# Kernel tuning notes

Hardware: AMD Instinct MI355X
Metric: run time of the kernel (lower is better)

Reference implementation:

```python
"""Hybrid autoregressive decoder trunk: DEPTH post-norm (DeepNorm) layers.

Each layer:
  1. token-mixing sub-layer: ONE combined input projection of the (normalised) stream is
     partitioned into three parallel mixers plus three per-channel merge gates:
       A) short gated convolution  y = B * conv3(C * x_in)        (512 channels)
       B) chunked gated linear attention (GLA), 4 heads, low-rank forget gate
       C) multi-head latent attention (MLA), low-rank q / kv, decoupled rotary key
     each branch is mapped to D_MODEL by its row block of one branch projection,
     merged by sigmoid gates computed from the input, then one output projection;
     x <- LayerNorm(alpha * x + mix(x))
  2. hierarchical MoE: top-1 expert group, then top-2 experts inside the group,
     experts are SwiGLU MLPs;  x <- LayerNorm(alpha * x + moe(x))
  3. per-layer input embedding: x <- LayerNorm(alpha * x + sigmoid(x Wg + bg) * (p[i] Wp))

Inputs:  x (BATCH, SEQ, D_MODEL) f32, p (DEPTH, BATCH, SEQ, PLE_DIM) f32,
         positions (BATCH, SEQ) int32, per-layer weights stacked on a leading DEPTH axis.
Output:  (BATCH, SEQ, D_MODEL).
"""
import jax, jax.numpy as jnp
from jax import lax

D_MODEL = 1024
BATCH = 1
SEQ = 16384
DEPTH = 4

PLE_DIM = 256
SC_WIDTH = 512
SC_CONV = 3
GLA_HEADS = 4
GLA_DK = 64
GLA_DV = 128
GLA_GATE_RANK = 16
GLA_TAU = 16.0
GLA_CHUNK = 64
MLA_HEADS = 4
MLA_NOPE = 128
MLA_ROPE = 64
MLA_V = 128
MLA_Q_RANK = 256
MLA_KV_RANK = 128
ROPE_THETA = 10000.0
Q_BLOCK = 128
N_GROUPS = 8
EXPERTS_PER_GROUP = 8
N_EXPERTS = N_GROUPS * EXPERTS_PER_GROUP
TOP_K = 2
EXPERT_HIDDEN = 256
MOE_BLOCK = 128
DN_ALPHA = (2 * DEPTH) ** 0.25
DN_BETA = (8 * DEPTH) ** -0.25
LN_EPS = 1e-5
RMS_EPS = 1e-6

GLA_QK = GLA_HEADS * GLA_DK
GLA_VW = GLA_HEADS * GLA_DV
MLA_QK = MLA_NOPE + MLA_ROPE
MLA_VW = MLA_HEADS * MLA_V
IN_SPLIT_SIZES = (SC_WIDTH, SC_WIDTH, SC_WIDTH,
                  GLA_QK, GLA_QK, GLA_VW, GLA_GATE_RANK, GLA_VW,
                  MLA_Q_RANK, MLA_KV_RANK, MLA_ROPE,
                  D_MODEL, D_MODEL, D_MODEL)
IN_WIDTH = 3 * SC_WIDTH + 2 * GLA_QK + 2 * GLA_VW + GLA_GATE_RANK + MLA_Q_RANK + MLA_KV_RANK + MLA_ROPE + 3 * D_MODEL
BR_WIDTH = SC_WIDTH + GLA_VW + MLA_VW


def _split_points():
    pts, acc = [], 0
    for s in IN_SPLIT_SIZES[:-1]:
        acc += s
        pts.append(acc)
    return pts


def layer_norm(x, g, b):
    xf = x.astype(jnp.float32)
    mu = jnp.mean(xf, axis=-1, keepdims=True)
    xc = xf - mu
    var = jnp.mean(xc * xc, axis=-1, keepdims=True)
    return (xc * lax.rsqrt(var + LN_EPS) * g + b).astype(x.dtype)


def rms_norm(x, g):
    xf = x.astype(jnp.float32)
    return (xf * lax.rsqrt(jnp.mean(xf * xf, axis=-1, keepdims=True) + RMS_EPS) * g).astype(x.dtype)


def rope_tables(positions, dim):
    inv = 1.0 / (ROPE_THETA ** (jnp.arange(0, dim, 2, dtype=jnp.float32) / dim))
    ang = positions.astype(jnp.float32)[..., None] * inv
    return jnp.cos(ang), jnp.sin(ang)


def apply_rope(x, cos, sin):
    xf = x.astype(jnp.float32)
    x1, x2 = jnp.split(xf, 2, axis=-1)
    c, s = cos[:, :, None, :], sin[:, :, None, :]
    return jnp.concatenate([x1 * c - x2 * s, x1 * s + x2 * c], axis=-1).astype(x.dtype)


def short_gated_conv(b_gate, c_gate, xv, w_conv):
    u = c_gate * xv
    y = lax.conv_general_dilated(u, w_conv[:, None, :].astype(u.dtype), window_strides=(1,),
                                 padding=[(SC_CONV - 1, 0)],
                                 dimension_numbers=('NWC', 'WIO', 'NWC'),
                                 feature_group_count=u.shape[-1])
    return b_gate * y


def gla_chunked(q, k, v, log_a, r, norm_g):
    """Chunked GLA: S_t = diag(a_t) S_{t-1} + k_t^T v_t, o_t = q_t S_t.
    q, k, log_a: (B, S, GLA_QK); v, r: (B, S, GLA_VW). Returns (B, S, GLA_VW)."""
    B, S, _ = q.shape
    C, N, H = GLA_CHUNK, S // GLA_CHUNK, GLA_HEADS
    f32 = jnp.float32
    qf = q.astype(f32).reshape(B, N, C, H, GLA_DK) * (GLA_DK ** -0.5)
    kf = k.astype(f32).reshape(B, N, C, H, GLA_DK)
    vf = v.astype(f32).reshape(B, N, C, H, GLA_DV)
    g = log_a.astype(f32).reshape(B, N, C, H, GLA_DK)
    b = jnp.cumsum(g, axis=2)
    b_last = b[:, :, -1]
    q_e = qf * jnp.exp(b)
    k_e = kf * jnp.exp(-b)
    k_t = kf * jnp.exp(b_last[:, :, None] - b)
    causal = jnp.tril(jnp.ones((C, C), dtype=bool))
    a = jnp.einsum('bnihd,bnjhd->bnhij', q_e, k_e)
    a = jnp.where(causal, a, 0.0)
    o_intra = jnp.einsum('bnhij,bnjhe->bnihe', a, vf)
    kv = jnp.einsum('bnjhd,bnjhe->bnhde', k_t, vf)
    decay = jnp.exp(b_last)

    def step(state, inp):
        kv_n, d_n = inp
        return d_n[..., None] * state + kv_n, state

    _, s_prev = lax.scan(step, jnp.zeros((B, H, GLA_DK, GLA_DV), f32),
                         (jnp.moveaxis(kv, 1, 0), jnp.moveaxis(decay, 1, 0)))
    s_prev = jnp.moveaxis(s_prev, 0, 1)
    o_inter = jnp.einsum('bnihd,bnhde->bnihe', q_e, s_prev)
    o = (o_intra + o_inter).reshape(B, S, H, GLA_DV)
    o = rms_norm(o, norm_g) * jax.nn.silu(r.astype(f32).reshape(B, S, H, GLA_DV))
    return o.reshape(B, S, GLA_VW).astype(v.dtype)


def causal_block_attention(q, k, v):
    """Dense causal softmax attention swept over Q_BLOCK-query blocks.
    q, k: (B, S, H, Dqk), v: (B, S, H, Dv) -> (B, S, H, Dv)."""
    B, S, H, Dh = q.shape
    nqb = S // Q_BLOCK
    scale = Dh ** -0.5
    qb = jnp.moveaxis(q.reshape(B, nqb, Q_BLOCK, H, Dh), 1, 0)
    k_pos = jnp.arange(S)

    def one_block(args):
        q_blk, blk = args
        s = jnp.einsum('bqhd,bkhd->bhqk', q_blk, k, preferred_element_type=jnp.float32) * scale
        q_pos = blk * Q_BLOCK + jnp.arange(Q_BLOCK)
        s = jnp.where(k_pos[None, :] <= q_pos[:, None], s, -jnp.inf)
        pr = jax.nn.softmax(s, axis=-1)
        return jnp.einsum('bhqk,bkhd->bqhd', pr.astype(v.dtype), v)

    out = lax.map(one_block, (qb, jnp.arange(nqb)))
    return jnp.moveaxis(out, 0, 1).reshape(B, S, H, v.shape[-1])


def mla(c_q, c_kv, k_rope_raw, q_norm_g, kv_norm_g, w_uq, w_ukv, cos, sin):
    B, S, _ = c_q.shape
    H = MLA_HEADS
    q = (rms_norm(c_q, q_norm_g) @ w_uq).reshape(B, S, H, MLA_QK)
    q_nope, q_rope = q[..., :MLA_NOPE], q[..., MLA_NOPE:]
    kv = (rms_norm(c_kv, kv_norm_g) @ w_ukv).reshape(B, S, H, MLA_NOPE + MLA_V)
    k_nope, v = kv[..., :MLA_NOPE], kv[..., MLA_NOPE:]
    q_rope = apply_rope(q_rope, cos, sin)
    k_rope = apply_rope(k_rope_raw[:, :, None, :], cos, sin)
    q = jnp.concatenate([q_nope, q_rope], axis=-1)
    k = jnp.concatenate([k_nope, jnp.broadcast_to(k_rope, (B, S, H, MLA_ROPE))], axis=-1)
    return causal_block_attention(q, k, v).reshape(B, S, MLA_VW)


def hier_moe(x, w_grp, b_grp, w_exp, b_exp, w_gate, w_up, w_down):
    """Top-1 group then top-2 experts in that group; gate = p(group) * softmax(top-2 logits)."""
    B, S, D = x.shape
    T = B * S
    xt = x.reshape(T, D)
    grp_logits = (xt @ w_grp).astype(jnp.float32) + b_grp
    grp_prob = jax.nn.softmax(grp_logits, axis=-1)
    g_top = jnp.argmax(grp_logits, axis=-1)
    p_g = jnp.take_along_axis(grp_prob, g_top[:, None], axis=1)[:, 0]
    exp_logits = jnp.einsum('td,dge->tge', xt, w_exp).astype(jnp.float32) + b_exp
    sel = jnp.take_along_axis(exp_logits, g_top[:, None, None], axis=1)[:, 0]
    top_vals, top_idx = lax.top_k(sel, TOP_K)
    weights = p_g[:, None] * jax.nn.softmax(top_vals, axis=-1)
    expert_id = g_top[:, None] * EXPERTS_PER_GROUP + top_idx

    A = T * TOP_K
    flat_e = expert_id.reshape(A).astype(jnp.int32)
    order = jnp.argsort(flat_e)
    sorted_e = flat_e[order]
    counts = jnp.zeros((N_EXPERTS,), jnp.int32).at[flat_e].add(1)
    padded = (counts + MOE_BLOCK - 1) // MOE_BLOCK * MOE_BLOCK
    pad_end = jnp.cumsum(padded)
    pad_start = pad_end - padded
    start = jnp.cumsum(counts) - counts
    dest = pad_start[sorted_e] + jnp.arange(A, dtype=jnp.int32) - start[sorted_e]
    nb = -(-A // MOE_BLOCK) + N_EXPERTS
    row_token = jnp.full((nb * MOE_BLOCK,), T, jnp.int32).at[dest].set((order // TOP_K).astype(jnp.int32))
    block_expert = jnp.minimum(jnp.searchsorted(pad_end, jnp.arange(nb) * MOE_BLOCK, side='right'),
                               N_EXPERTS - 1)
    x_pad = jnp.concatenate([xt, jnp.zeros((1, D), xt.dtype)], axis=0)

    def run_block(args):
        tok, e = args
        xb = x_pad[tok]
        h = jax.nn.silu(xb @ w_gate[e]) * (xb @ w_up[e])
        return h @ w_down[e]

    y_rows = lax.map(run_block, (row_token.reshape(nb, MOE_BLOCK), block_expert))
    y_rows = y_rows.reshape(nb * MOE_BLOCK, D)
    y_assign = jnp.zeros((A, D), y_rows.dtype).at[order].set(y_rows[dest])
    y = jnp.sum(y_assign.reshape(T, TOP_K, D).astype(jnp.float32) * weights[..., None], axis=1)
    return y.reshape(B, S, D).astype(x.dtype)


def setup_inputs(seed: int = 0) -> dict:
    key = jax.random.key(seed)
    ks = iter(jax.random.split(key, 32))
    f32 = jnp.float32

    def nrm(shape, fan_in, scale=1.0):
        return jax.random.normal(next(ks), shape, f32) * (scale * fan_in ** -0.5)

    def gain(shape):
        return 1.0 + 0.02 * jax.random.normal(next(ks), shape, f32)

    def bias(shape):
        return 0.01 * jax.random.normal(next(ks), shape, f32)

    L = DEPTH
    return {
        "x": jax.random.normal(next(ks), (BATCH, SEQ, D_MODEL), f32),
        "p": jax.random.normal(next(ks), (DEPTH, BATCH, SEQ, PLE_DIM), f32),
        "positions": jnp.broadcast_to(jnp.arange(SEQ, dtype=jnp.int32)[None, :], (BATCH, SEQ)),
        "ln0_g": gain((D_MODEL,)),
        "ln0_b": bias((D_MODEL,)),
        "w_in": nrm((L, D_MODEL, IN_WIDTH), D_MODEL),
        "w_conv": nrm((L, SC_CONV, SC_WIDTH), SC_CONV),
        "w_gla_gate": nrm((L, GLA_GATE_RANK, GLA_QK), GLA_GATE_RANK),
        "b_gla_gate": bias((L, GLA_QK)),
        "gla_norm_g": gain((L, GLA_DV)),
        "mla_q_norm_g": gain((L, MLA_Q_RANK)),
        "mla_kv_norm_g": gain((L, MLA_KV_RANK)),
        "w_uq": nrm((L, MLA_Q_RANK, MLA_HEADS * MLA_QK), MLA_Q_RANK),
        "w_ukv": nrm((L, MLA_KV_RANK, MLA_HEADS * (MLA_NOPE + MLA_V)), MLA_KV_RANK),
        "w_br": nrm((L, BR_WIDTH, D_MODEL), SC_WIDTH, DN_BETA),
        "w_o": nrm((L, D_MODEL, D_MODEL), D_MODEL, DN_BETA),
        "ln1_g": gain((L, D_MODEL)),
        "ln1_b": bias((L, D_MODEL)),
        "w_grp": nrm((L, D_MODEL, N_GROUPS), D_MODEL),
        "b_grp": bias((L, N_GROUPS)),
        "w_exp": nrm((L, D_MODEL, N_GROUPS, EXPERTS_PER_GROUP), D_MODEL),
        "b_exp": bias((L, N_GROUPS, EXPERTS_PER_GROUP)),
        "w_gate": nrm((L, N_EXPERTS, D_MODEL, EXPERT_HIDDEN), D_MODEL),
        "w_up": nrm((L, N_EXPERTS, D_MODEL, EXPERT_HIDDEN), D_MODEL, DN_BETA),
        "w_down": nrm((L, N_EXPERTS, EXPERT_HIDDEN, D_MODEL), EXPERT_HIDDEN, DN_BETA),
        "ln2_g": gain((L, D_MODEL)),
        "ln2_b": bias((L, D_MODEL)),
        "w_ple_gate": nrm((L, D_MODEL, D_MODEL), D_MODEL),
        "b_ple_gate": bias((L, D_MODEL)),
        "w_ple_up": nrm((L, PLE_DIM, D_MODEL), PLE_DIM, DN_BETA),
        "ln3_g": gain((L, D_MODEL)),
        "ln3_b": bias((L, D_MODEL)),
    }


def reference(x, p, positions, ln0_g, ln0_b, w_in, w_conv, w_gla_gate, b_gla_gate, gla_norm_g,
              mla_q_norm_g, mla_kv_norm_g, w_uq, w_ukv, w_br, w_o, ln1_g, ln1_b,
              w_grp, b_grp, w_exp, b_exp, w_gate, w_up, w_down, ln2_g, ln2_b,
              w_ple_gate, b_ple_gate, w_ple_up, ln3_g, ln3_b):
    cos, sin = rope_tables(positions, MLA_ROPE)
    split_pts = _split_points()
    x = layer_norm(x, ln0_g, ln0_b)
    for i in range(DEPTH):
        h = x @ w_in[i]
        (a_b, a_c, a_x, gq, gk, gv, g_lr, g_r, c_q, c_kv, k_rope,
         gt_a, gt_b, gt_c) = jnp.split(h, split_pts, axis=-1)
        y_a = short_gated_conv(a_b, a_c, a_x, w_conv[i])
        log_a = jax.nn.log_sigmoid((g_lr @ w_gla_gate[i]).astype(jnp.float32) + b_gla_gate[i]) / GLA_TAU
        y_b = gla_chunked(gq, gk, gv, log_a, g_r, gla_norm_g[i])
        y_c = mla(c_q, c_kv, k_rope, mla_q_norm_g[i], mla_kv_norm_g[i],
                  w_uq[i], w_ukv[i], cos, sin)
        wb = w_br[i]
        merged = (jax.nn.sigmoid(gt_a) * (y_a @ wb[:SC_WIDTH])
                  + jax.nn.sigmoid(gt_b) * (y_b @ wb[SC_WIDTH:SC_WIDTH + GLA_VW])
                  + jax.nn.sigmoid(gt_c) * (y_c @ wb[SC_WIDTH + GLA_VW:]))
        x = layer_norm(DN_ALPHA * x + merged @ w_o[i], ln1_g[i], ln1_b[i])
        y_m = hier_moe(x, w_grp[i], b_grp[i], w_exp[i], b_exp[i], w_gate[i], w_up[i], w_down[i])
        x = layer_norm(DN_ALPHA * x + y_m, ln2_g[i], ln2_b[i])
        ple = jax.nn.sigmoid(x @ w_ple_gate[i] + b_ple_gate[i]) * (p[i] @ w_ple_up[i])
        x = layer_norm(DN_ALPHA * x + ple, ln3_g[i], ln3_b[i])
    return x
```

## Files before the change

### kernel.hip

```cpp
#include <hip/hip_runtime.h>
#include <hip/hip_bf16.h>
#include <stdint.h>

constexpr int T = 16384, D = 1024, DEPTH = 4, PLE = 256;
constexpr int NE = 64, EH = 256;
constexpr int INW = 6608;
constexpr int O_GV = 2048;
constexpr float DN_ALPHA = 1.681792830507429f;
constexpr int LCAP = 32768;
#define LAS __attribute__((address_space(3)))
typedef unsigned short bf16_t;
typedef short bf16x8 __attribute__((ext_vector_type(8)));
typedef float f32x4 __attribute__((ext_vector_type(4)));
typedef float f32x16 __attribute__((ext_vector_type(16)));
typedef unsigned u32x4 __attribute__((ext_vector_type(4)));
typedef unsigned u32x2 __attribute__((ext_vector_type(2)));
constexpr int NBLK = 256, NTHR = 512;
constexpr int STAGE_BYTES = 131072, LDS_BYTES = 147456 + 512, XBW_OFF = 147456 + 256;
constexpr int HW = 6144;
constexpr int H_AB = 0, H_AC = 512, H_AX = 1024, H_GQ = 1536, H_GK = 1792, H_GR = 2048, H_CQ = 2560, H_CKV = 2816, H_KR = 2944, H_GLR = 3008, H_GTA = 3072, H_GTB = 4096, H_GTC = 5120;

__device__ __forceinline__ unsigned cvt_pk_bf16(float lo, float hi) { unsigned r; asm volatile("v_cvt_pk_bf16_f32 %0, %1, %2" : "=v"(r) : "v"(lo), "v"(hi)); return r; }
constexpr int WTAB_OFF = 147456;
__device__ __forceinline__ int tid_now() {
    const unsigned hw = (unsigned)__builtin_amdgcn_s_getreg((5 << 11) | 4) & 63u;
    extern __shared__ __attribute__((aligned(16))) unsigned char smem_tid[];
    const int w = __builtin_amdgcn_readfirstlane(*(volatile LAS int*)((LAS unsigned char*)smem_tid + WTAB_OFF + 4 * hw));
    int l = (int)__builtin_amdgcn_mbcnt_hi(~0u, __builtin_amdgcn_mbcnt_lo(~0u, 0u));
    asm volatile("" : "+v"(l));
    return w * 64 + l; }
__device__ __forceinline__ void tid_setup() {
    const unsigned hw = (unsigned)__builtin_amdgcn_s_getreg((5 << 11) | 4) & 63u;
    extern __shared__ __attribute__((aligned(16))) unsigned char smem_tid[];
    if ((threadIdx.x & 63) == 0) *(volatile LAS int*)((LAS unsigned char*)smem_tid + WTAB_OFF + 4 * hw) = (int)(threadIdx.x >> 6);
    __syncthreads(); }
__device__ __forceinline__ int sgpr_now(int v) { asm volatile("" : "+s"(v)); return v; }
__device__ __forceinline__ float bf2f(bf16_t b) { return __uint_as_float(((unsigned)b) << 16); }
__device__ __forceinline__ float bflo(unsigned w) { return __uint_as_float(w << 16); }
__device__ __forceinline__ float bfhi(unsigned w) { return __uint_as_float(w & 0xffff0000u); }

namespace ge {
constexpr int BM = 256, BK = 64, HALF = 128, HTB = HALF * BK * 2;
__device__ __forceinline__ int lds_byte(int r, int c) { const int st = (r >> 4) * 2 + (c >> 5), rr = r & 15, cc = c & 31, ob = rr * 64 + cc * 2; return st * 1024 + (ob ^ (((ob >> 9) & 1) << 5)); }
__device__ __forceinline__ void stage_rc(int b, int& R, int& C) { const int st = b / 1024, sb = b % 1024, swz = sb ^ (((sb >> 9) & 1) << 5); R = (st >> 1) * 16 + swz / 64; C = (st & 1) * 32 + (swz % 64) / 2; }
__device__ __forceinline__ int perm32(int rho) { const int n = rho >> 4, i = rho & 15; return 8 * (i >> 2) + 4 * n + (i & 3); }
struct Unit { int pm, pn, g; };
typedef f32x4 Acc[2][2][4][2];

template <class Epi, class Sched, bool GATHER>
__device__ __forceinline__ void gemm_stream(LAS unsigned char* lds, const int K, const int lda, const int ldb, const Sched& S, const Epi& E) {
    const int tid = tid_now(), wid = __builtin_amdgcn_readfirstlane(tid >> 6), lane = tid & 63, wr = wid >> 2, wc = wid & 3, fr = lane & 15, fq = lane >> 4;
    const int nt = K / BK;
    Unit cur, nxt; int ui = 0;
    if (!S.next(0, cur)) return;
    unsigned voffA[2][2], nvoffA[2][2], voffB[2][2];
#pragma unroll
    for (int i = 0; i < 2; ++i) { int R, C; stage_rc(tid * 16 + i * 8192, R, C); const int Rb = (R & ~31) + perm32(R & 31);
        voffB[0][i] = (unsigned)(Rb * ldb + C) * 2u; voffB[1][i] = (unsigned)((Rb + 128) * ldb + C) * 2u;
        if constexpr (GATHER) { voffA[0][i] = (unsigned)(S.arow(cur, R) * lda + C) * 2u; voffA[1][i] = (unsigned)(S.arow(cur, R + 128) * lda + C) * 2u; }
        else { voffA[0][i] = (unsigned)(R * lda + C) * 2u; voffA[1][i] = (unsigned)((R + 128) * lda + C) * 2u; }
        nvoffA[0][i] = voffA[0][i]; nvoffA[1][i] = voffA[1][i]; }
    const size_t kstep = (size_t)(BK * 2);
    const unsigned ldsw = (unsigned)wid * 1024u;
    const int aoff = lds_byte(wr * 64 + fr, fq * 8), boff = lds_byte(wc * 32 + fr, fq * 8);
#define GE_SA(b, h) (((b) * 2 + (h)) * HTB)
#define GE_SB(b, h) ((4 + (b) * 2 + (h)) * HTB)
#define GE_STAGE(bufoff, gbase, voff) do { _Pragma("unroll") for (int _i = 0; _i < 2; ++_i) \
        __builtin_amdgcn_global_load_lds((const unsigned*)((const char*)(gbase) + (voff)[_i]), (LAS unsigned*)(lds + (bufoff) + ldsw + _i * 8192), 16, 0, 0); } while (0)
#define GE_LDA(dst, b, h) do { _Pragma("unroll") for (int m = 0; m < 4; ++m) _Pragma("unroll") for (int k = 0; k < 2; ++k) dst[m][k] = *(const LAS bf16x8*)(lds + GE_SA(b, h) + aoff + m * 2048 + k * 1024); } while (0)
#define GE_LDB(dst, b, h) do { _Pragma("unroll") for (int n = 0; n < 2; ++n) _Pragma("unroll") for (int k = 0; k < 2; ++k) dst[n][k] = *(const LAS bf16x8*)(lds + GE_SB(b, h) + boff + n * 2048 + k * 1024); } while (0)
#define GE_MMA(ai, bj, At, Bt) do { __builtin_amdgcn_s_setprio(1); _Pragma("unroll") for (int m = 0; m < 4; ++m) _Pragma("unroll") for (int n = 0; n < 2; ++n) _Pragma("unroll") for (int k = 0; k < 2; ++k) \
        acc[ai][bj][m][n] = __builtin_amdgcn_mfma_f32_16x16x32_bf16(Bt[n][k], At[m][k], acc[ai][bj][m][n], 0, 0, 0); __builtin_amdgcn_s_setprio(0); } while (0)
#define GE_WAIT_V(n) asm volatile("s_waitcnt vmcnt(" #n ")" ::: "memory")
#define GE_WAIT_L(n) asm volatile("s_waitcnt lgkmcnt(" #n ")" ::: "memory")
#define GE_BAR __builtin_amdgcn_s_barrier()
#define GE_SCHED __builtin_amdgcn_sched_barrier(0)
    Acc acc;
#pragma unroll
    for (int a = 0; a < 2; ++a)
#pragma unroll
        for (int b = 0; b < 2; ++b)
#pragma unroll
            for (int m = 0; m < 4; ++m)
#pragma unroll
                for (int n = 0; n < 2; ++n) acc[a][b][m][n] = (f32x4){0.f, 0.f, 0.f, 0.f};
    bf16x8 At[4][2], B0[2][2], B1[2][2];
    const char* cA = S.aptr(cur); const char* cB = S.bptr(cur);
    GE_STAGE(GE_SB(0, 0), cB, voffB[0]); GE_STAGE(GE_SA(0, 0), cA, voffA[0]); GE_STAGE(GE_SB(0, 1), cB, voffB[1]); GE_STAGE(GE_SA(0, 1), cA, voffA[1]);
    if (wr == 1) GE_BAR;
    GE_WAIT_V(4); GE_BAR;
    GE_STAGE(GE_SB(1, 0), cB + kstep, voffB[0]); GE_STAGE(GE_SA(1, 0), cA + kstep, voffA[0]); GE_STAGE(GE_SB(1, 1), cB + kstep, voffB[1]);
    GE_WAIT_V(6); GE_BAR;
    for (;;) {
        const bool has_next = S.next(ui + 1, nxt);
        const char* nA = has_next ? S.aptr(nxt) : cA; const char* nB = has_next ? S.bptr(nxt) : cB;
#pragma unroll 1
        for (int t = 0; t < nt; t += 2) {
            const bool last = (t == nt - 2);
            const char* a1 = cA + (size_t)(t + 1) * kstep;
            const char* a2 = last ? nA : cA + (size_t)(t + 2) * kstep; const char* b2 = last ? nB : cB + (size_t)(t + 2) * kstep;
            const char* a3 = a2 + kstep; const char* b3 = b2 + kstep;
            if constexpr (GATHER) { if (last && has_next) {
#pragma unroll
                for (int i = 0; i < 2; ++i) { int R, C; stage_rc(tid * 16 + i * 8192, R, C);
                    nvoffA[0][i] = (unsigned)(S.arow(nxt, R) * lda + C) * 2u; nvoffA[1][i] = (unsigned)(S.arow(nxt, R + 128) * lda + C) * 2u; } } }
            unsigned va2[2][2];
#pragma unroll
            for (int h = 0; h < 2; ++h)
#pragma unroll
                for (int i = 0; i < 2; ++i) va2[h][i] = (GATHER && last) ? nvoffA[h][i] : voffA[h][i];
            GE_LDB(B0, 0, 0); GE_SCHED; GE_LDA(At, 0, 0); GE_STAGE(GE_SA(1, 1), a1, voffA[1]);
            GE_WAIT_L(8); GE_BAR; GE_WAIT_L(0); GE_MMA(0, 0, At, B0); GE_BAR; GE_SCHED;
            GE_LDB(B1, 0, 1); GE_STAGE(GE_SB(0, 0), b2, voffB[0]);
            GE_BAR; GE_WAIT_L(0); GE_MMA(0, 1, At, B1); GE_BAR;
            GE_LDA(At, 0, 1); GE_STAGE(GE_SA(0, 0), a2, va2[0]);
            GE_BAR; GE_WAIT_L(0); GE_MMA(1, 0, At, B0); GE_BAR; GE_SCHED;
            GE_STAGE(GE_SB(0, 1), b2, voffB[1]);
            GE_WAIT_V(6); GE_BAR; GE_MMA(1, 1, At, B1); GE_BAR;
            GE_LDB(B0, 1, 0); GE_SCHED; GE_LDA(At, 1, 0); GE_STAGE(GE_SA(0, 1), a2, va2[1]);
            GE_WAIT_L(8); GE_BAR; GE_WAIT_L(0); GE_MMA(0, 0, At, B0); GE_BAR; GE_SCHED;
            GE_LDB(B1, 1, 1); GE_STAGE(GE_SB(1, 0), b3, voffB[0]);
            GE_BAR; GE_WAIT_L(0); GE_MMA(0, 1, At, B1); GE_BAR;
            GE_LDA(At, 1, 1); GE_STAGE(GE_SA(1, 0), a3, va2[0]);
            GE_BAR; GE_WAIT_L(0); GE_MMA(1, 0, At, B0); GE_BAR; GE_SCHED;
            GE_STAGE(GE_SB(1, 1), b3, voffB[1]);
            GE_WAIT_V(6); GE_BAR; GE_MMA(1, 1, At, B1); GE_BAR;
        }
        { int tz = tid; asm volatile("" : "+v"(tz));
          const int wid2 = tz >> 6, lane2 = tz & 63; E(acc, cur, wid2 >> 2, wid2 & 3, lane2 & 15, lane2 >> 4); }
        if (!has_next) break;
#pragma unroll
        for (int a = 0; a < 2; ++a)
#pragma unroll
            for (int b = 0; b < 2; ++b)
#pragma unroll
                for (int m = 0; m < 4; ++m)
#pragma unroll
                    for (int n = 0; n < 2; ++n) acc[a][b][m][n] = (f32x4){0.f, 0.f, 0.f, 0.f};
        cur = nxt; cA = nA; cB = nB; ++ui;
        if (GATHER) {
#pragma unroll
            for (int h = 0; h < 2; ++h)
#pragma unroll
                for (int i = 0; i < 2; ++i) voffA[h][i] = nvoffA[h][i]; }
    }
    GE_WAIT_V(0);
    if (wr == 0) GE_BAR;
    GE_BAR;
#undef GE_SA
#undef GE_SB
#undef GE_STAGE
#undef GE_LDA
#undef GE_LDB
#undef GE_MMA
#undef GE_WAIT_V
#undef GE_WAIT_L
#undef GE_BAR
#undef GE_SCHED
}
__device__ __forceinline__ void tile_order(int L, int nM, int nN, int& pm, int& pn) {
    const int nwg = nM * nN; int wgid = L;
    { const int q = nwg / 8, r = nwg % 8, xcd = wgid % 8, off = wgid / 8; wgid = (xcd < r ? xcd * (q + 1) : r * (q + 1) + (xcd - r) * q) + off; }
    const int nig = 8 * nN, gid = wgid / nig, fm = gid * 8, gsz = (nM - fm) < 8 ? (nM - fm) : 8;
    pm = fm + ((wgid % nig) % gsz); pn = (wgid % nig) / gsz;
}
}
struct MapInMain { __device__ __forceinline__ int operator()(int s) const {
    if (s < 2048) return s;
    if (s < 2560) return 2576 + (s - 2048);
    if (s < 2816) return 3088 + (s - 2560);
    if (s < 2944) return 3344 + (s - 2816);
    if (s < 3008) return 3472 + (s - 2944);
    if (s < 3024) return 2560 + (s - 3008);
    if (s < 3072) return -1;
    return 3536 + (s - 3072); } };
struct MapOff { int off; __device__ __forceinline__ int operator()(int s) const { return off + s; } };struct MegaP {
    const float* w_in; bf16_t* Wb_in; bf16_t* Wb_gv; const bf16_t* Xb; bf16_t* Hp; bf16_t* GVt; float* ssq_q; float* ssq_kv;
};
struct SchedIn {
    const char* Xb; const char* Wm; const char* Wg; int c, G, gv;
    __device__ __forceinline__ bool next(int i, ge::Unit& u) const {
        const int L = i * G + c;
        if (gv) { if (L >= 128) return false; u.g = 0; u.pm = L >> 1; u.pn = 8 + (L & 1); return true; }
        if (L >= 1536) return false;
        if (L < 1408) { u.g = 0; ge::tile_order(L, 64, 22, u.pm, u.pn); if (u.pn >= 8) u.pn += 2; } else { u.g = 1; const int l = L - 1408; u.pm = l & 1; u.pn = l >> 1; }
        return true; }
    __device__ __forceinline__ const char* aptr(const ge::Unit& u) const { return u.g == 0 ? Xb + (size_t)u.pm * 256 * D * 2 : Wg + (size_t)u.pm * 256 * D * 2; }
    __device__ __forceinline__ const char* bptr(const ge::Unit& u) const { return u.g == 0 ? Wm + (size_t)u.pn * 256 * D * 2 : Xb + (size_t)u.pn * 256 * D * 2; }
};
template <int GV> struct EpiIn {
    bf16_t* Hp; bf16_t* GVt; float* ssq_q; float* ssq_kv;
    __device__ __forceinline__ void operator()(const ge::Acc& acc, const ge::Unit& u, int wr, int wc, int fr, int fq) const {
        if (GV == 0 || (GV == 2 && u.g == 0)) {
            const int row0 = u.pm * 256 + wr * 64 + fr, col0 = u.pn * 256 + wc * 32 + 8 * fq;
            const bool sg = u.pn >= 12;
#pragma unroll
            for (int ai = 0; ai < 2; ++ai)
#pragma unroll
                for (int m = 0; m < 4; ++m) { const int row = row0 + ai * 128 + m * 16; bf16_t* rp = Hp + (size_t)row * HW + col0;
                    float sq0 = 0.f, sq1 = 0.f;
#pragma unroll
                    for (int bj = 0; bj < 2; ++bj) { f32x4 v0 = acc[ai][bj][m][0], v1 = acc[ai][bj][m][1];
                        if (sg) {
#pragma unroll
                            for (int j = 0; j < 4; ++j) { v0[j] = 1.f / (1.f + __expf(-v0[j])); v1[j] = 1.f / (1.f + __expf(-v1[j])); } }
                        const float s = v0[0] * v0[0] + v0[1] * v0[1] + v0[2] * v0[2] + v0[3] * v0[3] + v1[0] * v1[0] + v1[1] * v1[1] + v1[2] * v1[2] + v1[3] * v1[3];
                        if (bj == 0) sq0 = s; else sq1 = s;
                        u32x4 o = {cvt_pk_bf16(v0[0], v0[1]), cvt_pk_bf16(v0[2], v0[3]), cvt_pk_bf16(v1[0], v1[1]), cvt_pk_bf16(v1[2], v1[3])};
                        *(u32x4*)(rp + bj * 128) = o; }
                    if (u.pn == 10 || u.pn == 11) {
                        float s = (u.pn == 10) ? (sq0 + sq1) : sq0;
                        s += __shfl_xor(s, 16); s += __shfl_xor(s, 32);
                        if (fq == 0) { float* dst = (u.pn == 10 ? ssq_q : ssq_kv); dst[(size_t)wc * T + row] = s; } } }
        } else {
#pragma unroll
            for (int ai = 0; ai < 2; ++ai)
#pragma unroll
                for (int m = 0; m < 4; ++m) { const int r = u.pm * 256 + ai * 128 + wr * 64 + m * 16 + fr, h = r >> 7, e = r & 127;
#pragma unroll
                    for (int bj = 0; bj < 2; ++bj) { const int t0 = u.pn * 256 + bj * 128 + wc * 32 + 8 * fq;
                        const int chunk = t0 >> 6, p0 = (t0 & 48) + ((t0 & 8) >> 1);
                        bf16_t* base = GVt + ((size_t)(chunk * 4 + h) * 128 + e) * 64;
                        const f32x4 v0 = acc[ai][bj][m][0], v1 = acc[ai][bj][m][1];
                        u32x2 o0 = {cvt_pk_bf16(v0[0], v0[1]), cvt_pk_bf16(v0[2], v0[3])}, o1 = {cvt_pk_bf16(v1[0], v1[1]), cvt_pk_bf16(v1[2], v1[3])};
                        *(u32x2*)(base + p0) = o0; *(u32x2*)(base + p0 + 8) = o1; } }
        }
    }
};
constexpr float QSCALE = 0.07216878364870322f * 1.4426950408889634f;
struct MapQ { __device__ __forceinline__ int operator()(int s) const {
    if (s < 512) return (s >> 7) * 192 + (s & 127);
    const int s2 = s - 512, bj = s2 >> 7, w = s2 & 127; return (w >> 5) * 192 + 128 + bj * 32 + (w & 31); } };
struct MapKV { int voff; __device__ __forceinline__ int operator()(int s) const { return (s >> 7) * 256 + voff + (s & 127); } };

struct MlaP {
    const float* w_uq; const float* w_ukv; const float* qn_g; const float* kvn_g;
    bf16_t* Wb_uq; bf16_t* Wb_uk; bf16_t* Wb_uv;
    const bf16_t* Hp; const float* ssq_q; const float* ssq_kv; const float* cs; const float* sn;
    bf16_t* Qb; bf16_t* KnImg; bf16_t* VtImg; bf16_t* KrImg; float* Opart; float* MLpart; float* Yc;
};
__device__ __forceinline__ float rstd4(const float* ssq, int row, float invw) {
    const float s = (ssq[row] + ssq[T + row]) + (ssq[2 * T + row] + ssq[3 * T + row]); return rsqrtf(s * invw + 1e-6f); }

template <int mode> struct SchedMla { const char* A; const char* B; int c, G;
    __device__ __forceinline__ bool next(int i, ge::Unit& u) const {
        const int L = i * G + c; u.g = mode;
        if (mode == 0) { if (L >= 192) return false; u.pm = L / 3; u.pn = L % 3; }
        else if (mode == 1) { if (L >= 128) return false; u.pm = L >> 1; u.pn = L & 1; }
        else { if (L >= 128) return false; u.pm = L & 1; u.pn = L >> 1; }
        return true; }
    __device__ __forceinline__ const char* aptr(const ge::Unit& u) const { return mode == 2 ? A + (size_t)u.pm * 256 * 256 * 2 : A + (size_t)u.pm * 256 * HW * 2; }
    __device__ __forceinline__ const char* bptr(const ge::Unit& u) const { return mode == 2 ? B + (size_t)u.pn * 256 * HW * 2 : B + (size_t)u.pn * 256 * 256 * 2; }
};
template <int MODE> struct EpiMla { MlaP p;
    __device__ __forceinline__ void operator()(const ge::Acc& acc, const ge::Unit& u, int wr, int wc, int fr, int fq) const {
        if constexpr (MODE == 0) {
#pragma unroll
            for (int ai = 0; ai < 2; ++ai)
#pragma unroll
                for (int m = 0; m < 4; ++m) { asm volatile("" ::: "memory"); const int t = u.pm * 256 + ai * 128 + wr * 64 + m * 16 + fr; const float rs = rstd4(p.ssq_q, t, 1.f / 256.f) * QSCALE;
                    if (u.pn < 2) {
#pragma unroll
                        for (int bj = 0; bj < 2; ++bj) { const int c0 = u.pn * 256 + bj * 128 + wc * 32 + 8 * fq, head = c0 >> 7, dim = c0 & 127;
                            const f32x4 v0 = acc[ai][bj][m][0] * rs, v1 = acc[ai][bj][m][1] * rs;
                            u32x4 o = {cvt_pk_bf16(v0[0], v0[1]), cvt_pk_bf16(v0[2], v0[3]), cvt_pk_bf16(v1[0], v1[1]), cvt_pk_bf16(v1[2], v1[3])};
                            *(u32x4*)(p.Qb + (size_t)t * 768 + head * 192 + dim) = o; }
                    } else { const int head = wc, i0 = 8 * fq;
                        float o1[8], o2[8];
#pragma unroll
                        for (int n = 0; n < 2; ++n) { const f32x4 c4 = *(const f32x4*)(p.cs + (size_t)t * 32 + i0 + 4 * n), s4 = *(const f32x4*)(p.sn + (size_t)t * 32 + i0 + 4 * n);
#pragma unroll
                            for (int j = 0; j < 4; ++j) { const float x1 = acc[ai][0][m][n][j] * rs, x2 = acc[ai][1][m][n][j] * rs; o1[4 * n + j] = x1 * c4[j] - x2 * s4[j]; o2[4 * n + j] = x1 * s4[j] + x2 * c4[j]; } }
                        u32x4 a = {cvt_pk_bf16(o1[0], o1[1]), cvt_pk_bf16(o1[2], o1[3]), cvt_pk_bf16(o1[4], o1[5]), cvt_pk_bf16(o1[6], o1[7])};
                        u32x4 b = {cvt_pk_bf16(o2[0], o2[1]), cvt_pk_bf16(o2[2], o2[3]), cvt_pk_bf16(o2[4], o2[5]), cvt_pk_bf16(o2[6], o2[7])};
                        *(u32x4*)(p.Qb + (size_t)t * 768 + head * 192 + 128 + i0) = a; *(u32x4*)(p.Qb + (size_t)t * 768 + head * 192 + 160 + i0) = b; } }
        } else if constexpr (MODE == 1) {
#pragma unroll
            for (int ai = 0; ai < 2; ++ai)
#pragma unroll
                for (int m = 0; m < 4; ++m) { asm volatile("" ::: "memory"); const int t = u.pm * 256 + ai * 128 + wr * 64 + m * 16 + fr; const float rs = rstd4(p.ssq_kv, t, 1.f / 128.f);
                    const int tile = t >> 6, key = t & 63;
#pragma unroll
                    for (int bj = 0; bj < 2; ++bj) { const int c0 = u.pn * 256 + bj * 128 + wc * 32 + 8 * fq, head = c0 >> 7, chunk = (c0 & 127) >> 3;
                        const f32x4 v0 = acc[ai][bj][m][0] * rs, v1 = acc[ai][bj][m][1] * rs;
                        u32x4 o = {cvt_pk_bf16(v0[0], v0[1]), cvt_pk_bf16(v0[2], v0[3]), cvt_pk_bf16(v1[0], v1[1]), cvt_pk_bf16(v1[2], v1[3])};
                        *(u32x4*)((char*)p.KnImg + ((size_t)(head * 256 + tile) * 16384) + key * 256 + ((chunk ^ (key & 15)) << 4)) = o; } }
        } else {
#pragma unroll
            for (int bj = 0; bj < 2; ++bj) { const int t0 = u.pn * 256 + bj * 128 + wc * 32 + 8 * fq;
                float rs[8];
#pragma unroll
                for (int j = 0; j < 8; ++j) rs[j] = rstd4(p.ssq_kv, t0 + j, 1.f / 128.f);
                const int tile = t0 >> 6, p0 = (t0 & 48) + ((t0 & 8) >> 1);
#pragma unroll
                for (int ai = 0; ai < 2; ++ai)
#pragma unroll
                    for (int m = 0; m < 4; ++m) { asm volatile("" ::: "memory"); const int r = u.pm * 256 + ai * 128 + wr * 64 + m * 16 + fr, head = r >> 7, d = r & 127;
                        char* base = (char*)p.VtImg + ((size_t)(head * 256 + tile) * 16384) + d * 128;
                        const f32x4 v0 = acc[ai][bj][m][0], v1 = acc[ai][bj][m][1];
                        u32x2 o0 = {cvt_pk_bf16(v0[0] * rs[0], v0[1] * rs[1]), cvt_pk_bf16(v0[2] * rs[2], v0[3] * rs[3])};
                        u32x2 o1 = {cvt_pk_bf16(v1[0] * rs[4], v1[1] * rs[5]), cvt_pk_bf16(v1[2] * rs[6], v1[3] * rs[7])};
                        const int sw = (d >> 1) & 7, pa = p0, pb = p0 + 8;
                        *(u32x2*)(base + (((pa >> 3) ^ sw) << 4) + (pa & 7) * 2) = o0;
                        *(u32x2*)(base + (((pb >> 3) ^ sw) << 4) + (pb & 7) * 2) = o1; } }
        }
    }
};
__device__ __forceinline__ void kr_phase(const MlaP& p, int gtid, int gthreads) {
    for (int idx = gtid; idx < T * 4; idx += gthreads) { const int t = idx >> 2, c = idx & 3, i0 = 8 * c;
        const u32x4 a = *(const u32x4*)(p.Hp + (size_t)t * HW + H_KR + i0), b = *(const u32x4*)(p.Hp + (size_t)t * HW + H_KR + 32 + i0);
        float o1[8], o2[8];
#pragma unroll
        for (int n = 0; n < 2; ++n) { const f32x4 c4 = *(const f32x4*)(p.cs + (size_t)t * 32 + i0 + 4 * n), s4 = *(const f32x4*)(p.sn + (size_t)t * 32 + i0 + 4 * n);
#pragma unroll
            for (int j = 0; j < 4; ++j) { const int e = 4 * n + j; const unsigned wa = a[e >> 1], wb = b[e >> 1];
                const float x1 = (e & 1) ? bfhi(wa) : bflo(wa), x2 = (e & 1) ? bfhi(wb) : bflo(wb);
                o1[e] = x1 * c4[j] - x2 * s4[j]; o2[e] = x1 * s4[j] + x2 * c4[j]; } }
        u32x4 oa = {cvt_pk_bf16(o1[0], o1[1]), cvt_pk_bf16(o1[2], o1[3]), cvt_pk_bf16(o1[4], o1[5]), cvt_pk_bf16(o1[6], o1[7])};
        u32x4 ob = {cvt_pk_bf16(o2[0], o2[1]), cvt_pk_bf16(o2[2], o2[3]), cvt_pk_bf16(o2[4], o2[5]), cvt_pk_bf16(o2[6], o2[7])};
        const int tile = t >> 6, key = t & 63, sw = (key >> 1) & 7;
        char* base = (char*)p.KrImg + (size_t)tile * 8192 + key * 128;
        *(u32x4*)(base + ((c ^ sw) << 4)) = oa; *(u32x4*)(base + (((c + 4) ^ sw) << 4)) = ob; }
}
constexpr int ATT_STEPS = 130;
__device__ __forceinline__ void attn_item(LAS unsigned char* lds, const MlaP& p, int head, int b, int j0, int j1, int slot) {
    const int tid = tid_now(), wid = __builtin_amdgcn_readfirstlane(tid >> 6), lane = tid & 63, q = lane & 31, hh = lane >> 5;
    const int trow = b * 256 + wid * 32 + q;
    bf16x8 qf[12];
    { const bf16_t* qp = p.Qb + (size_t)trow * 768 + head * 192 + 8 * hh;
#pragma unroll
      for (int s = 0; s < 12; ++s) qf[s] = *(const bf16x8*)(qp + 16 * s); }
    f32x16 O[4];
#pragma unroll
    for (int d = 0; d < 4; ++d)
#pragma unroll
        for (int r = 0; r < 16; ++r) O[d][r] = 0.f;
    float m_run = -1e30f, l_run = 0.f;
    const char* knb = (const char*)p.KnImg + (size_t)head * 256 * 16384; const char* vtb = (const char*)p.VtImg + (size_t)head * 256 * 16384; const char* krb = (const char*)p.KrImg;
    const unsigned lo = (unsigned)lane * 16u;
#define AT_ISSUE(j, bi) do { const unsigned _bo = (unsigned)(bi) * 40960u; \
        __builtin_amdgcn_global_load_lds((const unsigned*)(knb + (size_t)(j) * 16384 + (wid * 2) * 1024 + lo), (LAS unsigned*)(lds + _bo + (wid * 2) * 1024), 16, 0, 0); \
        __builtin_amdgcn_global_load_lds((const unsigned*)(knb + (size_t)(j) * 16384 + (wid * 2 + 1) * 1024 + lo), (LAS unsigned*)(lds + _bo + (wid * 2 + 1) * 1024), 16, 0, 0); \
        __builtin_amdgcn_global_load_lds((const unsigned*)(krb + (size_t)(j) * 8192 + wid * 1024 + lo), (LAS unsigned*)(lds + _bo + 16384 + wid * 1024), 16, 0, 0); \
        __builtin_amdgcn_global_load_lds((const unsigned*)(vtb + (size_t)(j) * 16384 + (wid * 2) * 1024 + lo), (LAS unsigned*)(lds + _bo + 24576 + (wid * 2) * 1024), 16, 0, 0); \
        __builtin_amdgcn_global_load_lds((const unsigned*)(vtb + (size_t)(j) * 16384 + (wid * 2 + 1) * 1024 + lo), (LAS unsigned*)(lds + _bo + 24576 + (wid * 2 + 1) * 1024), 16, 0, 0); } while (0)
    const int kn_off0 = q * 256, kn_sw = q & 15, kr_off0 = q * 128, kr_sw = (q >> 1) & 7;
    const int vt_sw = (q >> 1) & 7;
    AT_ISSUE(j0, 0);
    for (int j = j0; j < j1; ++j) {
        const int cur = (j - j0) & 1;
        if (j + 1 < j1) { AT_ISSUE(j + 1, cur ^ 1); asm volatile("s_waitcnt vmcnt(5)" ::: "memory"); }
        else { asm volatile("s_waitcnt vmcnt(0)" ::: "memory"); }
        __builtin_amdgcn_s_barrier(); asm volatile("" ::: "memory");
        const int jj = j - 4 * b;
        if (!(jj >= 0 && 64 * jj > 32 * wid + 31)) {
            LAS unsigned char* bb = lds + cur * 40960;
            f32x16 S0, S1;
#pragma unroll
            for (int r = 0; r < 16; ++r) { S0[r] = 0.f; S1[r] = 0.f; }
#pragma unroll
            for (int s = 0; s < 8; ++s) {
                const bf16x8 k0 = *(const LAS bf16x8*)(bb + kn_off0 + (((2 * s + hh) ^ kn_sw) << 4));
                const bf16x8 k1 = *(const LAS bf16x8*)(bb + 8192 + kn_off0 + (((2 * s + hh) ^ kn_sw) << 4));
                S0 = __builtin_amdgcn_mfma_f32_32x32x16_bf16(k0, qf[s], S0, 0, 0, 0);
                S1 = __builtin_amdgcn_mfma_f32_32x32x16_bf16(k1, qf[s], S1, 0, 0, 0); }
#pragma unroll
            for (int s = 0; s < 4; ++s) {
                const bf16x8 k0 = *(const LAS bf16x8*)(bb + 16384 + kr_off0 + (((2 * s + hh) ^ kr_sw) << 4));
                const bf16x8 k1 = *(const LAS bf16x8*)(bb + 16384 + 4096 + kr_off0 + (((2 * s + hh) ^ kr_sw) << 4));
                S0 = __builtin_amdgcn_mfma_f32_32x32x16_bf16(k0, qf[8 + s], S0, 0, 0, 0);
                S1 = __builtin_amdgcn_mfma_f32_32x32x16_bf16(k1, qf[8 + s], S1, 0, 0, 0); }
            if (jj >= 0) {
                const int dq = wid * 32 + q - 64 * jj - 4 * hh;
                const float NEG = -__builtin_inff();
#pragma unroll
                for (int r = 0; r < 16; ++r) { const int c = (r & 3) + 8 * (r >> 2);
                    if (c > dq) S0[r] = NEG;
                    if (c + 32 > dq) S1[r] = NEG; } }
            float mx = S0[0];
#pragma unroll
            for (int r = 1; r < 16; ++r) mx = fmaxf(mx, S0[r]);
#pragma unroll
            for (int r = 0; r < 16; ++r) mx = fmaxf(mx, S1[r]);
            { auto rr = __builtin_amdgcn_permlane32_swap(__float_as_uint(mx), __float_as_uint(mx), false, false); mx = fmaxf(__uint_as_float(rr[0]), __uint_as_float(rr[1])); }
            const float mn = fmaxf(m_run, mx), alpha = __builtin_amdgcn_exp2f(m_run - mn);
            m_run = mn;
            float sum = 0.f;
#pragma unroll
            for (int r = 0; r < 16; ++r) { S0[r] = __builtin_amdgcn_exp2f(S0[r] - mn); S1[r] = __builtin_amdgcn_exp2f(S1[r] - mn); sum += S0[r] + S1[r]; }
            l_run = l_run * alpha + sum;
            bf16x8 pf[4];
#pragma unroll
            for (int h2 = 0; h2 < 2; ++h2) {
                u32x4 a = {cvt_pk_bf16(S0[8 * h2 + 0], S0[8 * h2 + 1]), cvt_pk_bf16(S0[8 * h2 + 2], S0[8 * h2 + 3]), cvt_pk_bf16(S0[8 * h2 + 4], S0[8 * h2 + 5]), cvt_pk_bf16(S0[8 * h2 + 6], S0[8 * h2 + 7])};
                u32x4 c = {cvt_pk_bf16(S1[8 * h2 + 0], S1[8 * h2 + 1]), cvt_pk_bf16(S1[8 * h2 + 2], S1[8 * h2 + 3]), cvt_pk_bf16(S1[8 * h2 + 4], S1[8 * h2 + 5]), cvt_pk_bf16(S1[8 * h2 + 6], S1[8 * h2 + 7])};
                pf[h2] = *(bf16x8*)&a; pf[2 + h2] = *(bf16x8*)&c; }
#pragma unroll
            for (int d = 0; d < 4; ++d) {
#pragma unroll
                for (int r = 0; r < 16; ++r) O[d][r] *= alpha;
#pragma unroll
                for (int s2 = 0; s2 < 4; ++s2) {
                    const bf16x8 vf = *(const LAS bf16x8*)(bb + 24576 + (d * 32 + q) * 128 + (((2 * s2 + hh) ^ vt_sw) << 4));
                    O[d] = __builtin_amdgcn_mfma_f32_32x32x16_bf16(vf, pf[s2], O[d], 0, 0, 0); } }
        }
        asm volatile("" ::: "memory"); __builtin_amdgcn_s_barrier(); asm volatile("" ::: "memory");
    }
#undef AT_ISSUE
    { auto rr = __builtin_amdgcn_permlane32_swap(__float_as_uint(l_run), __float_as_uint(l_run), false, false); l_run = __uint_as_float(rr[0]) + __uint_as_float(rr[1]); }
    float* op = p.Opart + ((size_t)slot * 256 + wid * 32 + q) * 128 + 4 * hh;
#pragma unroll
    for (int d = 0; d < 4; ++d)
#pragma unroll
        for (int g = 0; g < 4; ++g) { f32x4 v = {O[d][4 * g], O[d][4 * g + 1], O[d][4 * g + 2], O[d][4 * g + 3]}; *(f32x4*)(op + d * 32 + g * 8) = v; }
    if (hh == 0) { float* ml = p.MLpart + ((size_t)slot * 256 + wid * 32 + q) * 2; ml[0] = m_run; ml[1] = l_run; }
}
__device__ __forceinline__ void attn_phase(LAS unsigned char* lds, const MlaP& p, int c) {
    int L = ATT_STEPS * c; const int Lend = L + ATT_STEPS;
    while (L < Lend) {
        const int head = L / 8320, rem = L - head * 8320;
        int b = (int)((sqrtf(1.f + 2.f * (float)rem) - 1.f) * 0.5f);
        while (2 * b * (b + 1) > rem) --b;
        while (2 * (b + 1) * (b + 2) <= rem) ++b;
        const int j0 = rem - 2 * b * (b + 1), nt = 4 * (b + 1);
        const int j1 = min(nt, j0 + (Lend - L));
        attn_item(lds, p, head, b, j0, j1, head * 64 + b + c);
        L += j1 - j0;
    }
}
struct GlaP {
    const bf16_t* Hp; const bf16_t* GVt; const float* wg; const float* bg; const float* ng; const float* wconv;
    bf16_t* QE; float* OI; float* kvT; float* decay; bf16_t* spT; bf16_t* Yab; bf16_t* Ybb; bf16_t* Ycb;
    const float* Opart; const float* MLpart;
};
__device__ __forceinline__ int pos16(int i) { return (i & 48) | ((i & 4) << 1) | ((i & 8) >> 1) | (i & 3); }
__device__ __forceinline__ void gla_g1(LAS unsigned char* lds, const GlaP& p, int c, int G) {
    const int tid = tid_now(), wid = __builtin_amdgcn_readfirstlane(tid >> 6), lane = tid & 63, l31 = lane & 31, hh = lane >> 5;
    LAS float* bsm = (LAS float*)lds; LAS float* gtot = (LAS float*)(lds + 17408); LAS float* blast = (LAS float*)(lds + 19456);
    LAS unsigned char* qeL = lds + 20480; LAS unsigned char* keL = lds + 28672; LAS unsigned char* ktL = lds + 36864;
    const int eb = wid & 3, hb = wid >> 2;
    for (int u = c; u < 1024; u += G) {
        const int n = u >> 2, h = u & 3;
        bf16x8 vf[4];
        { const bf16_t* vp = p.GVt + ((size_t)u * 128 + eb * 32 + l31) * 64 + 8 * hh;
#pragma unroll
          for (int s4 = 0; s4 < 4; ++s4) vf[s4] = *(const bf16x8*)(vp + 16 * s4); }
        { const int d = tid & 63, g = tid >> 6;
          float w[16];
#pragma unroll
          for (int r = 0; r < 16; ++r) w[r] = p.wg[r * 256 + h * 64 + d];
          const float bias = p.bg[h * 64 + d];
          float cs[8]; float run = 0.f;
#pragma unroll
          for (int k = 0; k < 8; ++k) { const int i = 8 * g + k;
              const u32x4 g0 = *(const u32x4*)(p.Hp + (size_t)(64 * n + i) * HW + H_GLR), g1 = *(const u32x4*)(p.Hp + (size_t)(64 * n + i) * HW + H_GLR + 8);
              float la = bias;
#pragma unroll
              for (int r = 0; r < 4; ++r) { la += bflo(g0[r]) * w[2 * r] + bfhi(g0[r]) * w[2 * r + 1]; la += bflo(g1[r]) * w[8 + 2 * r] + bfhi(g1[r]) * w[8 + 2 * r + 1]; }
              const float ls = (fminf(la, 0.f) - log1pf(expf(-fabsf(la)))) * (1.f / 16.f);
              run += ls; cs[k] = run; }
          gtot[g * 64 + d] = run;
          __syncthreads();
          float pre = 0.f, tot = 0.f;
#pragma unroll
          for (int gg = 0; gg < 8; ++gg) { const float v = gtot[gg * 64 + d]; tot += v; if (gg < g) pre += v; }
#pragma unroll
          for (int k = 0; k < 8; ++k) bsm[(8 * g + k) * 68 + d] = pre + cs[k];
          if (g == 0) { blast[d] = tot; p.decay[(size_t)u * 64 + d] = expf(tot); } }
        __syncthreads();
        { const int i = tid >> 3, cc = tid & 7, d0 = 8 * cc; const size_t t = (size_t)64 * n + i;
          const u32x4 qv = *(const u32x4*)(p.Hp + t * HW + H_GQ + h * 64 + d0), kv = *(const u32x4*)(p.Hp + t * HW + H_GK + h * 64 + d0);
          float b[8], bl[8];
          { const f32x4 b0 = *(const LAS f32x4*)(bsm + i * 68 + d0), b1 = *(const LAS f32x4*)(bsm + i * 68 + d0 + 4), l0 = *(const LAS f32x4*)(blast + d0), l1 = *(const LAS f32x4*)(blast + d0 + 4);
#pragma unroll
            for (int j = 0; j < 4; ++j) { b[j] = b0[j]; b[4 + j] = b1[j]; bl[j] = l0[j]; bl[4 + j] = l1[j]; } }
          float qe[8], ke[8], kt[8];
#pragma unroll
          for (int j = 0; j < 8; ++j) { const float qq = (j & 1) ? bfhi(qv[j >> 1]) : bflo(qv[j >> 1]), kk = (j & 1) ? bfhi(kv[j >> 1]) : bflo(kv[j >> 1]);
              qe[j] = qq * 0.125f * expf(b[j]); ke[j] = kk * expf(-b[j]); kt[j] = kk * expf(bl[j] - b[j]); }
          const u32x4 qo = {cvt_pk_bf16(qe[0], qe[1]), cvt_pk_bf16(qe[2], qe[3]), cvt_pk_bf16(qe[4], qe[5]), cvt_pk_bf16(qe[6], qe[7])};
          const u32x4 ko = {cvt_pk_bf16(ke[0], ke[1]), cvt_pk_bf16(ke[2], ke[3]), cvt_pk_bf16(ke[4], ke[5]), cvt_pk_bf16(ke[6], ke[7])};
          const int sw = (i >> 1) & 7;
          *(LAS u32x4*)(qeL + i * 128 + ((cc ^ sw) << 4)) = qo; *(LAS u32x4*)(keL + i * 128 + ((cc ^ sw) << 4)) = ko;
          *(u32x4*)(p.QE + t * 256 + h * 64 + d0) = qo;
          const int pi = pos16(i);
#pragma unroll
          for (int j = 0; j < 8; ++j) { const int d = d0 + j; const unsigned pk = cvt_pk_bf16(kt[j], 0.f);
              *(LAS unsigned short*)(ktL + d * 128 + (((pi >> 3) ^ ((d >> 1) & 7)) << 4) + (pi & 7) * 2) = (unsigned short)pk; } }
        __syncthreads();
        { f32x16 OT, KV;
#pragma unroll
          for (int r = 0; r < 16; ++r) { OT[r] = 0.f; KV[r] = 0.f; }
          const int sw = (l31 >> 1) & 7;
#pragma unroll
          for (int jb = 0; jb < 2; ++jb) {
              if (jb <= hb) {
                  f32x16 Sc;
#pragma unroll
                  for (int r = 0; r < 16; ++r) Sc[r] = 0.f;
#pragma unroll
                  for (int s = 0; s < 4; ++s) {
                      const bf16x8 ka = *(const LAS bf16x8*)(keL + (32 * jb + l31) * 128 + (((2 * s + hh) ^ sw) << 4));
                      const bf16x8 qb = *(const LAS bf16x8*)(qeL + (32 * hb + l31) * 128 + (((2 * s + hh) ^ sw) << 4));
                      Sc = __builtin_amdgcn_mfma_f32_32x32x16_bf16(ka, qb, Sc, 0, 0, 0); }
                  if (jb == hb) {
#pragma unroll
                      for (int r = 0; r < 16; ++r) { const int j = (r & 3) + 8 * (r >> 2) + 4 * hh; if (j > l31) Sc[r] = 0.f; } }
#pragma unroll
                  for (int h2 = 0; h2 < 2; ++h2) {
                      u32x4 a = {cvt_pk_bf16(Sc[8 * h2 + 0], Sc[8 * h2 + 1]), cvt_pk_bf16(Sc[8 * h2 + 2], Sc[8 * h2 + 3]), cvt_pk_bf16(Sc[8 * h2 + 4], Sc[8 * h2 + 5]), cvt_pk_bf16(Sc[8 * h2 + 6], Sc[8 * h2 + 7])};
                      OT = __builtin_amdgcn_mfma_f32_32x32x16_bf16(vf[2 * jb + h2], *(bf16x8*)&a, OT, 0, 0, 0); } } }
#pragma unroll
          for (int s4 = 0; s4 < 4; ++s4) {
              const bf16x8 kb = *(const LAS bf16x8*)(ktL + (32 * hb + l31) * 128 + (((2 * s4 + hh) ^ sw) << 4));
              KV = __builtin_amdgcn_mfma_f32_32x32x16_bf16(vf[s4], kb, KV, 0, 0, 0); }
          float* oi = p.OI + ((size_t)u * 8 + wid) * 1024 + lane;
#pragma unroll
          for (int r = 0; r < 16; ++r) oi[r * 64] = OT[r];
          float* kp = p.kvT + (size_t)u * 8192 + 32 * hb + l31;
#pragma unroll
          for (int r = 0; r < 16; ++r) { const int e = 32 * eb + (r & 3) + 8 * (r >> 2) + 4 * hh; kp[e * 64] = KV[r]; } }
        __syncthreads();
    }
}
__device__ __forceinline__ void gla_g2(const GlaP& p, int c) {
    if (tid_now() >= 128) return;
    const int idx = c * 128 + tid_now(), h = idx >> 13, ed = idx & 8191, d = idx & 63;
    float st = 0.f;
    for (int n0 = 0; n0 < 256; n0 += 8) {
        float kv[8], dc[8];
#pragma unroll
        for (int k = 0; k < 8; ++k) { const size_t u = (size_t)(n0 + k) * 4 + h; kv[k] = p.kvT[u * 8192 + ed]; dc[k] = p.decay[u * 64 + d]; }
#pragma unroll
        for (int k = 0; k < 8; ++k) { const size_t u = (size_t)(n0 + k) * 4 + h; p.spT[u * 8192 + ed] = (bf16_t)(cvt_pk_bf16(st, 0.f) & 0xffffu); st = fmaf(dc[k], st, kv[k]); }
    }
}
__device__ __forceinline__ void gla_g3(LAS unsigned char* lds, const GlaP& p, int c, int G) {
    const int tid = tid_now(), wid = __builtin_amdgcn_readfirstlane(tid >> 6), lane = tid & 63, l31 = lane & 31, hh = lane >> 5;
    LAS float* red = (LAS float*)lds;
    const int eb = wid & 3, ib = wid >> 2;
    for (int u = c; u < 1024; u += G) {
        const int n = u >> 2, h = u & 3;
        f32x16 O;
        { const float* oi = p.OI + ((size_t)u * 8 + wid) * 1024 + lane;
#pragma unroll
          for (int r = 0; r < 16; ++r) O[r] = oi[r * 64]; }
        const size_t t = (size_t)64 * n + 32 * ib + l31;
        { const bf16_t* sp = p.spT + ((size_t)u * 128 + 32 * eb + l31) * 64 + 8 * hh; const bf16_t* qp = p.QE + t * 256 + h * 64 + 8 * hh;
#pragma unroll
          for (int s = 0; s < 4; ++s) { const bf16x8 a = *(const bf16x8*)(sp + 16 * s), b = *(const bf16x8*)(qp + 16 * s); O = __builtin_amdgcn_mfma_f32_32x32x16_bf16(a, b, O, 0, 0, 0); } }
        float ss = 0.f;
#pragma unroll
        for (int r = 0; r < 16; ++r) ss += O[r] * O[r];
        { auto rr = __builtin_amdgcn_permlane32_swap(__float_as_uint(ss), __float_as_uint(ss), false, false); ss = __uint_as_float(rr[0]) + __uint_as_float(rr[1]); }
        __syncthreads();
        if (hh == 0) red[eb * 64 + 32 * ib + l31] = ss;
        __syncthreads();
        const int ti = 32 * ib + l31;
        const float tot = (red[ti] + red[64 + ti]) + (red[128 + ti] + red[192 + ti]);
        const float rs = rsqrtf(tot * (1.f / 128.f) + 1e-6f);
#pragma unroll
        for (int g = 0; g < 4; ++g) { const int e0 = 32 * eb + 8 * g + 4 * hh;
            const u32x2 rv = *(const u32x2*)(p.Hp + t * HW + H_GR + h * 128 + e0); const f32x4 gn = *(const f32x4*)(p.ng + e0);
            float y[4];
#pragma unroll
            for (int j = 0; j < 4; ++j) { const float r_ = (j & 1) ? bfhi(rv[j >> 1]) : bflo(rv[j >> 1]); y[j] = O[4 * g + j] * rs * gn[j] * (r_ / (1.f + __expf(-r_))); }
            u32x2 o = {cvt_pk_bf16(y[0], y[1]), cvt_pk_bf16(y[2], y[3])};
            *(u32x2*)(p.Ybb + t * 512 + h * 128 + e0) = o; }
    }
}
__device__ __forceinline__ void conv_phase(const GlaP& p, int gtid, int gthreads) {
    for (int idx = gtid; idx < T * 64; idx += gthreads) { const int t = idx >> 6, c0 = (idx & 63) * 8;
        float y[8];
#pragma unroll
        for (int j = 0; j < 8; ++j) y[j] = 0.f;
#pragma unroll
        for (int k = 0; k < 3; ++k) { const int tt = t - 2 + k; if (tt >= 0) {
            const u32x4 a = *(const u32x4*)(p.Hp + (size_t)tt * HW + H_AC + c0), x = *(const u32x4*)(p.Hp + (size_t)tt * HW + H_AX + c0);
            const f32x4 w0 = *(const f32x4*)(p.wconv + k * 512 + c0), w1 = *(const f32x4*)(p.wconv + k * 512 + c0 + 4);
#pragma unroll
            for (int j = 0; j < 4; ++j) { y[2 * j] += (j < 2 ? w0[2 * j] : w1[2 * j - 4]) * (bflo(a[j]) * bflo(x[j])); y[2 * j + 1] += (j < 2 ? w0[2 * j + 1] : w1[2 * j - 3]) * (bfhi(a[j]) * bfhi(x[j])); } } }
        const u32x4 b = *(const u32x4*)(p.Hp + (size_t)t * HW + H_AB + c0);
        u32x4 o;
#pragma unroll
        for (int j = 0; j < 4; ++j) o[j] = cvt_pk_bf16(bflo(b[j]) * y[2 * j], bfhi(b[j]) * y[2 * j + 1]);
        *(u32x4*)(p.Yab + (size_t)t * 512 + c0) = o; }
}
__device__ __forceinline__ void attn_combine_bf16(const GlaP& p, int gtid, int gthreads) {
    for (int idx = gtid; idx < 256 * 256 * 32; idx += gthreads) {
        const int dq = idx & 31, row = (idx >> 5) & 255, g = idx >> 13, head = g >> 6, b = g & 63;
        const int Ls = head * 8320 + 2 * b * (b + 1), Le = Ls + 4 * (b + 1);
        const int c0 = Ls / ATT_STEPS, c1 = (Le - 1) / ATT_STEPS;
        float M = -1e30f;
        for (int c = c0; c <= c1; ++c) M = fmaxf(M, p.MLpart[((size_t)(g + c) * 256 + row) * 2]);
        f32x4 acc = {0.f, 0.f, 0.f, 0.f}; float l = 0.f;
        for (int c = c0; c <= c1; ++c) { const size_t sl = (size_t)(g + c) * 256 + row; const float w = __builtin_amdgcn_exp2f(p.MLpart[sl * 2] - M);
            l += w * p.MLpart[sl * 2 + 1]; const f32x4 o = *(const f32x4*)(p.Opart + sl * 128 + dq * 4); acc += o * w; }
        const float il = 1.f / l;
        u32x2 o = {cvt_pk_bf16(acc[0] * il, acc[1] * il), cvt_pk_bf16(acc[2] * il, acc[3] * il)};
        *(u32x2*)(p.Ycb + (size_t)(b * 256 + row) * 512 + head * 128 + dq * 4) = o;
    }
}
struct P {
    const float *x, *pin; const int* pos;
    const float *ln0_g, *ln0_b, *w_in, *w_conv, *w_gg, *b_gg, *gla_ng, *qn_g, *kvn_g, *w_uq, *w_ukv, *w_br, *w_o, *ln1_g, *ln1_b, *w_grp, *b_grp, *w_exp, *b_exp,
                *w_gate, *w_up, *w_down, *ln2_g, *ln2_b, *w_pg, *b_pg, *w_pu, *ln3_g, *ln3_b;
    float* out;
    float *X, *Z, *cs, *sn, *ssq_q, *ssq_kv, *OI, *kvT, *decay, *MLpart, *ew;
    bf16_t *Xb, *Hp, *GVt, *Qb, *KnImg, *VtImg, *KrImg, *QE, *spT, *Yab, *Ybb, *Ycb, *Mgb, *Hbuf, *Ys, *Ub, *Pb;
    bf16_t *Wb_in, *Wb_gv, *Wb_uq, *Wb_uk, *Wb_uv, *Wb_br, *Wb_o, *Wb_gu, *Wb_d, *Wb_pg, *Wb_pu;
    int *cnt, *lists; unsigned* bar;
};
__device__ __forceinline__ MegaP mk_mega(const P& p) { MegaP m; m.w_in = p.w_in; m.Wb_in = p.Wb_in; m.Wb_gv = p.Wb_gv; m.Xb = p.Xb; m.Hp = p.Hp; m.GVt = p.GVt; m.ssq_q = p.ssq_q; m.ssq_kv = p.ssq_kv; return m; }
__device__ __forceinline__ MlaP mk_mla(const P& p) { MlaP q; q.w_uq = p.w_uq; q.w_ukv = p.w_ukv; q.qn_g = p.qn_g; q.kvn_g = p.kvn_g; q.Wb_uq = p.Wb_uq; q.Wb_uk = p.Wb_uk; q.Wb_uv = p.Wb_uv; q.Hp = p.Hp;
    q.ssq_q = p.ssq_q; q.ssq_kv = p.ssq_kv; q.cs = p.cs; q.sn = p.sn; q.Qb = p.Qb; q.KnImg = p.KnImg; q.VtImg = p.VtImg; q.KrImg = p.KrImg; q.Opart = p.Z; q.MLpart = p.MLpart; q.Yc = nullptr; return q; }
__device__ __forceinline__ GlaP mk_gla(const P& p, int layer) { GlaP g; g.Hp = p.Hp; g.GVt = p.GVt; g.wg = p.w_gg + layer * 16 * 256; g.bg = p.b_gg + layer * 256; g.ng = p.gla_ng + layer * 128; g.wconv = p.w_conv + layer * 3 * 512;
    g.QE = p.QE; g.OI = p.OI; g.kvT = p.kvT; g.decay = p.decay; g.spT = p.spT; g.Yab = p.Yab; g.Ybb = p.Ybb; g.Ycb = p.Ycb; g.Opart = p.Z; g.MLpart = p.MLpart; return g; }

struct CvJob { const float* W; bf16_t* Bt; const float* rs; int ldw, Ksrc, ldbt, n0, k0, kind, aux; };
struct MapId { __device__ __forceinline__ int operator()(int s) const { return s; } };
__device__ __forceinline__ int cv_map(int kind, int aux, int n) {
    if (kind == 0) return MapInMain{}(n);
    if (kind == 1) return aux + n;
    if (kind == 2) return MapQ{}(n);
    if (kind == 3) return MapKV{aux}(n);
    return n; }
__device__ __forceinline__ int cv_omap(int kind, int aux, int n) { return kind == 4 ? (n >> 7) * 256 + aux * 128 + (n & 127) : n; }
__device__ __forceinline__ bool cv_job(const P& p, int layer, int t, CvJob& j) {
    constexpr int S0 = 384, S1 = S0 + 32, S2 = S1 + 12, S3 = S2 + 8, S4 = S3 + 8, S5 = S4 + 96, S6 = S5 + 64, S7 = S6 + 64, S8 = S7 + 16, S9 = S8 + 1024, S10 = S9 + 1024, S11 = S10 + 1024;
    if (t >= S11) return false;
    j.rs = nullptr; j.aux = 0; j.kind = 5;
    if (t < S0) { j.W = p.w_in + (size_t)layer * D * INW; j.ldw = INW; j.Ksrc = D; j.Bt = p.Wb_in; j.ldbt = D; j.n0 = (t >> 2) * 64; j.k0 = (t & 3) * 256; j.kind = 0; }
    else if (t < S1) { const int u = t - S0; j.W = p.w_in + (size_t)layer * D * INW; j.ldw = INW; j.Ksrc = D; j.Bt = p.Wb_gv; j.ldbt = D; j.n0 = (u >> 2) * 64; j.k0 = (u & 3) * 256; j.kind = 1; j.aux = O_GV; }
    else if (t < S2) { const int u = t - S1; j.W = p.w_uq + (size_t)layer * 256 * 768; j.ldw = 768; j.Ksrc = 256; j.Bt = p.Wb_uq; j.ldbt = 256; j.n0 = u * 64; j.k0 = 0; j.kind = 2; j.rs = p.qn_g + layer * 256; }
    else if (t < S3) { const int u = t - S2; j.W = p.w_ukv + (size_t)layer * 128 * 1024; j.ldw = 1024; j.Ksrc = 128; j.Bt = p.Wb_uk; j.ldbt = 256; j.n0 = u * 64; j.k0 = 0; j.kind = 3; j.aux = 0; j.rs = p.kvn_g + layer * 128; }
    else if (t < S4) { const int u = t - S3; j.W = p.w_ukv + (size_t)layer * 128 * 1024; j.ldw = 1024; j.Ksrc = 128; j.Bt = p.Wb_uv; j.ldbt = 256; j.n0 = u * 64; j.k0 = 0; j.kind = 3; j.aux = 128; j.rs = p.kvn_g + layer * 128; }
    else if (t < S5) { const int u = t - S4, br = u >> 5, v = u & 31; j.W = p.w_br + (size_t)layer * 1536 * D + (size_t)br * 512 * D; j.ldw = D; j.Ksrc = 512; j.Bt = p.Wb_br + (size_t)br * 1024 * 512; j.ldbt = 512; j.n0 = (v >> 1) * 64; j.k0 = (v & 1) * 256; }
    else if (t < S6) { const int u = t - S5; j.W = p.w_o + (size_t)layer * D * D; j.ldw = D; j.Ksrc = D; j.Bt = p.Wb_o; j.ldbt = D; j.n0 = (u >> 2) * 64; j.k0 = (u & 3) * 256; }
    else if (t < S7) { const int u = t - S6; j.W = p.w_pg + (size_t)layer * D * D; j.ldw = D; j.Ksrc = D; j.Bt = p.Wb_pg; j.ldbt = D; j.n0 = (u >> 2) * 64; j.k0 = (u & 3) * 256; }
    else if (t < S8) { const int u = t - S7; j.W = p.w_pu + (size_t)layer * PLE * D; j.ldw = D; j.Ksrc = PLE; j.Bt = p.Wb_pu; j.ldbt = PLE; j.n0 = u * 64; j.k0 = 0; }
    else if (t < S9) { const int u = t - S8, e = u >> 4, v = u & 15; j.W = p.w_gate + ((size_t)layer * NE + e) * D * EH; j.ldw = EH; j.Ksrc = D; j.Bt = p.Wb_gu + (size_t)e * 512 * D; j.ldbt = D; j.n0 = (v >> 2) * 64; j.k0 = (v & 3) * 256; j.kind = 4; j.aux = 0; }
    else if (t < S10) { const int u = t - S9, e = u >> 4, v = u & 15; j.W = p.w_up + ((size_t)layer * NE + e) * D * EH; j.ldw = EH; j.Ksrc = D; j.Bt = p.Wb_gu + (size_t)e * 512 * D; j.ldbt = D; j.n0 = (v >> 2) * 64; j.k0 = (v & 3) * 256; j.kind = 4; j.aux = 1; }
    else { const int u = t - S10, e = u >> 4, v = u & 15; j.W = p.w_down + ((size_t)layer * NE + e) * EH * D; j.ldw = D; j.Ksrc = EH; j.Bt = p.Wb_d + (size_t)e * D * EH; j.ldbt = EH; j.n0 = v * 64; j.k0 = 0; }
    return true; }
__device__ __forceinline__ void cv_load(const CvJob& j, int tid, f32x4 (&v)[8]) {
    const int n4 = tid & 15, kr = tid >> 4; const int col = cv_map(j.kind, j.aux, j.n0 + 4 * n4);
#pragma unroll
    for (int r = 0; r < 8; ++r) { const int k = j.k0 + kr + 32 * r; v[r] = (f32x4){0.f, 0.f, 0.f, 0.f};
        if (col >= 0 && k < j.Ksrc) { v[r] = *(const f32x4*)(j.W + (size_t)k * j.ldw + col); if (j.rs) v[r] = v[r] * j.rs[k]; } }
}
__device__ __forceinline__ void ph_convert(LAS unsigned char* ldsl, const P& p, int layer) {
    LAS float* tile = (LAS float*)ldsl;
    const int tid = tid_now(), c = sgpr_now((int)blockIdx.x), G = gridDim.x;
    CvJob cur, nxt; f32x4 v[8], w[8];
    bool have = cv_job(p, layer, c, cur);
    if (have) cv_load(cur, tid, v);
    for (int t = c; have; t += G) {
        const bool hn = cv_job(p, layer, t + G, nxt);
        if (hn) cv_load(nxt, tid, w);
        __syncthreads();
        { const int n4 = tid & 15, kr = tid >> 4;
#pragma unroll
          for (int r = 0; r < 8; ++r) { LAS float* d = tile + (kr + 32 * r) * 65 + 4 * n4; d[0] = v[r][0]; d[1] = v[r][1]; d[2] = v[r][2]; d[3] = v[r][3]; } }
        __syncthreads();
        { const int kk = (tid & 127) * 2, nn = tid >> 7;
#pragma unroll
          for (int r = 0; r < 16; ++r) { const int n = nn + 4 * r;
              *(unsigned*)(cur.Bt + (size_t)cv_omap(cur.kind, cur.aux, cur.n0 + n) * cur.ldbt + cur.k0 + kk) = cvt_pk_bf16(tile[kk * 65 + n], tile[(kk + 1) * 65 + n]); } }
        have = hn; cur = nxt;
#pragma unroll
        for (int r = 0; r < 8; ++r) v[r] = w[r];
    }
    __syncthreads();
}

__device__ __forceinline__ float wsum(float v) {
#pragma unroll
    for (int o = 32; o > 0; o >>= 1) v += __shfl_xor(v, o);
    return v; }
template <int MODE>
__device__ __forceinline__ void ph_rows(const P& p, int layer) {
    const int lane = tid_now() & 63, gw = blockIdx.x * 8 + (tid_now() >> 6), nw = gridDim.x * 8;
    const float* gp = MODE == 0 ? p.ln0_g : MODE == 1 ? p.ln1_g + layer * D : MODE == 2 ? p.ln2_g + layer * D : p.ln3_g + layer * D;
    const float* bp = MODE == 0 ? p.ln0_b : MODE == 1 ? p.ln1_b + layer * D : MODE == 2 ? p.ln2_b + layer * D : p.ln3_b + layer * D;
    f32x4 gg[4], bb[4];
#pragma unroll
    for (int i = 0; i < 4; ++i) { gg[i] = *(const f32x4*)(gp + 256 * i + 4 * lane); bb[i] = *(const f32x4*)(bp + 256 * i + 4 * lane); }
    const float* in = MODE == 0 ? p.x : MODE == 2 ? p.X : p.Z;
    float* outf = (MODE == 3 && layer == DEPTH - 1) ? p.out : p.X;
    for (int row = gw; row < T; row += nw) {
        f32x4 v[4];
#pragma unroll
        for (int i = 0; i < 4; ++i) v[i] = *(const f32x4*)(in + (size_t)row * D + 256 * i + 4 * lane);
        if constexpr (MODE == 2) { const float w0 = p.ew[2 * row], w1 = p.ew[2 * row + 1];
#pragma unroll
            for (int i = 0; i < 4; ++i) { const u32x2 y0 = *(const u32x2*)(p.Ys + (size_t)(2 * row) * D + 256 * i + 4 * lane), y1 = *(const u32x2*)(p.Ys + (size_t)(2 * row + 1) * D + 256 * i + 4 * lane);
                v[i][0] = DN_ALPHA * v[i][0] + (w0 * bflo(y0[0]) + w1 * bflo(y1[0])); v[i][1] = DN_ALPHA * v[i][1] + (w0 * bfhi(y0[0]) + w1 * bfhi(y1[0]));
                v[i][2] = DN_ALPHA * v[i][2] + (w0 * bflo(y0[1]) + w1 * bflo(y1[1])); v[i][3] = DN_ALPHA * v[i][3] + (w0 * bfhi(y0[1]) + w1 * bfhi(y1[1])); } }
        float s = 0.f;
#pragma unroll
        for (int i = 0; i < 4; ++i) s += (v[i][0] + v[i][1]) + (v[i][2] + v[i][3]);
        const float mu = wsum(s) * (1.f / D);
        float q = 0.f;
#pragma unroll
        for (int i = 0; i < 4; ++i) { v[i] = v[i] - mu; q += (v[i][0] * v[i][0] + v[i][1] * v[i][1]) + (v[i][2] * v[i][2] + v[i][3] * v[i][3]); }
        const float rs = rsqrtf(wsum(q) * (1.f / D) + 1e-5f);
#pragma unroll
        for (int i = 0; i < 4; ++i) { v[i] = v[i] * rs * gg[i] + bb[i];
            *(f32x4*)(outf + (size_t)row * D + 256 * i + 4 * lane) = v[i];
            u32x2 o = {cvt_pk_bf16(v[i][0], v[i][1]), cvt_pk_bf16(v[i][2], v[i][3])};
            *(u32x2*)(p.Xb + (size_t)row * D + 256 * i + 4 * lane) = o; }
        if constexpr (MODE == 1) {
            const float* wg = p.w_grp + (size_t)layer * D * 8; const float* we = p.w_exp + (size_t)layer * D * 64;
            float gl[8];
#pragma unroll
            for (int g = 0; g < 8; ++g) gl[g] = 0.f;
#pragma unroll
            for (int i = 0; i < 4; ++i)
#pragma unroll
                for (int j = 0; j < 4; ++j) { const int k = 256 * i + 4 * lane + j; const f32x4 a = *(const f32x4*)(wg + k * 8), b = *(const f32x4*)(wg + k * 8 + 4); const float xv = v[i][j];
                    gl[0] = fmaf(xv, a[0], gl[0]); gl[1] = fmaf(xv, a[1], gl[1]); gl[2] = fmaf(xv, a[2], gl[2]); gl[3] = fmaf(xv, a[3], gl[3]);
                    gl[4] = fmaf(xv, b[0], gl[4]); gl[5] = fmaf(xv, b[1], gl[5]); gl[6] = fmaf(xv, b[2], gl[6]); gl[7] = fmaf(xv, b[3], gl[7]); }
            float mx = -INFINITY; int gt = 0;
#pragma unroll
            for (int g = 0; g < 8; ++g) { gl[g] = wsum(gl[g]) + p.b_grp[layer * 8 + g]; if (gl[g] > mx) { mx = gl[g]; gt = g; } }
            gt = __builtin_amdgcn_readfirstlane(gt);
            float sum = 0.f;
#pragma unroll
            for (int g = 0; g < 8; ++g) sum += expf(gl[g] - mx);
            const float pg = 1.f / sum;
            float el[8];
#pragma unroll
            for (int e = 0; e < 8; ++e) el[e] = 0.f;
#pragma unroll
            for (int i = 0; i < 4; ++i)
#pragma unroll
                for (int j = 0; j < 4; ++j) { const int k = 256 * i + 4 * lane + j; const f32x4 a = *(const f32x4*)(we + k * 64 + gt * 8), b = *(const f32x4*)(we + k * 64 + gt * 8 + 4); const float xv = v[i][j];
                    el[0] = fmaf(xv, a[0], el[0]); el[1] = fmaf(xv, a[1], el[1]); el[2] = fmaf(xv, a[2], el[2]); el[3] = fmaf(xv, a[3], el[3]);
                    el[4] = fmaf(xv, b[0], el[4]); el[5] = fmaf(xv, b[1], el[5]); el[6] = fmaf(xv, b[2], el[6]); el[7] = fmaf(xv, b[3], el[7]); }
            float v1 = -INFINITY, v2 = -INFINITY; int i1 = 0, i2 = 0;
#pragma unroll
            for (int e = 0; e < 8; ++e) { const float vv = wsum(el[e]) + p.b_exp[layer * 64 + gt * 8 + e];
                if (vv > v1) { v2 = v1; i2 = i1; v1 = vv; i1 = e; } else if (vv > v2) { v2 = vv; i2 = e; } }
            if (lane == 0) { const float e2 = expf(v2 - v1), w1 = pg / (1.f + e2), w2 = pg * e2 / (1.f + e2);
                const int ea = gt * 8 + i1, eb = gt * 8 + i2; int* cn = p.cnt + layer * 64;
                p.ew[2 * row] = w1; p.ew[2 * row + 1] = w2;
                const int pa = atomicAdd(&cn[ea], 1); p.lists[ea * LCAP + pa] = 2 * row;
                const int pb = atomicAdd(&cn[eb], 1); p.lists[eb * LCAP + pb] = 2 * row + 1; }
        }
    }
}

__device__ __forceinline__ void wsum8(float (&x)[8], int lane) {
    float y[4], z[2], w;
#pragma unroll
    for (int k = 0; k < 4; ++k) { const bool hi = lane & 32; const float snd = hi ? x[k] : x[k + 4], keep = hi ? x[k + 4] : x[k]; y[k] = keep + __shfl_xor(snd, 32); }
#pragma unroll
    for (int k = 0; k < 2; ++k) { const bool hi = lane & 16; const float snd = hi ? y[k] : y[k + 2], keep = hi ? y[k + 2] : y[k]; z[k] = keep + __shfl_xor(snd, 16); }
    { const bool hi = lane & 8; const float snd = hi ? z[0] : z[1], keep = hi ? z[1] : z[0]; w = keep + __shfl_xor(snd, 8); }
    w += __shfl_xor(w, 4); w += __shfl_xor(w, 2); w += __shfl_xor(w, 1);
#pragma unroll
    for (int k = 0; k < 8; ++k) x[k] = __int_as_float(__builtin_amdgcn_readlane(__float_as_int(w), (k >> 2) * 32 + ((k >> 1) & 1) * 16 + (k & 1) * 8));
}
__device__ __forceinline__ void ph_ln1_router(const P& p, int layer) {
    constexpr int RR = 2;
    const int tid = tid_now(), lane0 = tid & 63, gw = sgpr_now((int)blockIdx.x) * 8 + (tid >> 6), nw = gridDim.x * 8;
    const float* gp = p.ln1_g + layer * D; const float* bp = p.ln1_b + layer * D;
    const float* wg = p.w_grp + (size_t)layer * D * 8; const float* we = p.w_exp + (size_t)layer * D * 64;
    for (int row0 = gw * RR; row0 < T; row0 += nw * RR) {
        int lane = lane0; asm volatile("" : "+v"(lane));
        f32x4 v[RR][4];
#pragma unroll
        for (int r = 0; r < RR; ++r)
#pragma unroll
            for (int i = 0; i < 4; ++i) v[r][i] = *(const f32x4*)(p.Z + (size_t)(row0 + r) * D + 256 * i + 4 * lane);
#pragma unroll
        for (int r = 0; r < RR; ++r) {
            float s = 0.f;
#pragma unroll
            for (int i = 0; i < 4; ++i) s += (v[r][i][0] + v[r][i][1]) + (v[r][i][2] + v[r][i][3]);
            const float mu = wsum(s) * (1.f / D);
            float q = 0.f;
#pragma unroll
            for (int i = 0; i < 4; ++i) { v[r][i] = v[r][i] - mu; q += (v[r][i][0] * v[r][i][0] + v[r][i][1] * v[r][i][1]) + (v[r][i][2] * v[r][i][2] + v[r][i][3] * v[r][i][3]); }
            const float rs = rsqrtf(wsum(q) * (1.f / D) + 1e-5f);
#pragma unroll
            for (int i = 0; i < 4; ++i) { const f32x4 gg = *(const f32x4*)(gp + 256 * i + 4 * lane), bb = *(const f32x4*)(bp + 256 * i + 4 * lane);
                v[r][i] = v[r][i] * rs * gg + bb;
                *(f32x4*)(p.X + (size_t)(row0 + r) * D + 256 * i + 4 * lane) = v[r][i];
                u32x2 o = {cvt_pk_bf16(v[r][i][0], v[r][i][1]), cvt_pk_bf16(v[r][i][2], v[r][i][3])};
                *(u32x2*)(p.Xb + (size_t)(row0 + r) * D + 256 * i + 4 * lane) = o; } }
        float gl[RR][8];
#pragma unroll
        for (int r = 0; r < RR; ++r)
#pragma unroll
            for (int g = 0; g < 8; ++g) gl[r][g] = 0.f;
#pragma unroll
        for (int i = 0; i < 4; ++i) { asm volatile("" : "+v"(lane) :: "memory");
#pragma unroll
            for (int j = 0; j < 4; ++j) { const int k = 256 * i + 4 * lane + j; const f32x4 a = *(const f32x4*)(wg + k * 8), b = *(const f32x4*)(wg + k * 8 + 4);
#pragma unroll
                for (int r = 0; r < RR; ++r) { const float xv = v[r][i][j];
                    gl[r][0] = fmaf(xv, a[0], gl[r][0]); gl[r][1] = fmaf(xv, a[1], gl[r][1]); gl[r][2] = fmaf(xv, a[2], gl[r][2]); gl[r][3] = fmaf(xv, a[3], gl[r][3]);
                    gl[r][4] = fmaf(xv, b[0], gl[r][4]); gl[r][5] = fmaf(xv, b[1], gl[r][5]); gl[r][6] = fmaf(xv, b[2], gl[r][6]); gl[r][7] = fmaf(xv, b[3], gl[r][7]); } } }
        int gt[RR]; float pg[RR];
#pragma unroll
        for (int r = 0; r < RR; ++r) { wsum8(gl[r], lane);
            float mx = -INFINITY; int gi = 0;
#pragma unroll
            for (int g = 0; g < 8; ++g) { gl[r][g] += p.b_grp[layer * 8 + g]; if (gl[r][g] > mx) { mx = gl[r][g]; gi = g; } }
            float sum = 0.f;
#pragma unroll
            for (int g = 0; g < 8; ++g) sum += expf(gl[r][g] - mx);
            gt[r] = __builtin_amdgcn_readfirstlane(gi); pg[r] = 1.f / sum; }
        float el[RR][8];
#pragma unroll
        for (int r = 0; r < RR; ++r) {
#pragma unroll
            for (int e = 0; e < 8; ++e) el[r][e] = 0.f;
#pragma unroll
            for (int i = 0; i < 4; ++i) { asm volatile("" : "+v"(lane) :: "memory");
#pragma unroll
                for (int j = 0; j < 4; ++j) { const int k = 256 * i + 4 * lane + j; const f32x4 a = *(const f32x4*)(we + k * 64 + gt[r] * 8), b = *(const f32x4*)(we + k * 64 + gt[r] * 8 + 4); const float xv = v[r][i][j];
                    el[r][0] = fmaf(xv, a[0], el[r][0]); el[r][1] = fmaf(xv, a[1], el[r][1]); el[r][2] = fmaf(xv, a[2], el[r][2]); el[r][3] = fmaf(xv, a[3], el[r][3]);
                    el[r][4] = fmaf(xv, b[0], el[r][4]); el[r][5] = fmaf(xv, b[1], el[r][5]); el[r][6] = fmaf(xv, b[2], el[r][6]); el[r][7] = fmaf(xv, b[3], el[r][7]); } } }
#pragma unroll
        for (int r = 0; r < RR; ++r) { wsum8(el[r], lane);
            float v1 = -INFINITY, v2 = -INFINITY; int i1 = 0, i2 = 0;
#pragma unroll
            for (int e = 0; e < 8; ++e) { const float vv = el[r][e] + p.b_exp[layer * 64 + gt[r] * 8 + e];
                if (vv > v1) { v2 = v1; i2 = i1; v1 = vv; i1 = e; } else if (vv > v2) { v2 = vv; i2 = e; } }
            if (lane == 0) { const int row = row0 + r; const float e2 = expf(v2 - v1), w1 = pg[r] / (1.f + e2), w2 = pg[r] * e2 / (1.f + e2);
                const int ea = gt[r] * 8 + i1, eb = gt[r] * 8 + i2; int* cn = p.cnt + layer * 64;
                p.ew[2 * row] = w1; p.ew[2 * row + 1] = w2;
                const int pa = atomicAdd(&cn[ea], 1); p.lists[ea * LCAP + pa] = 2 * row;
                const int pb = atomicAdd(&cn[eb], 1); p.lists[eb * LCAP + pb] = 2 * row + 1; } }
    }
}
__device__ __forceinline__ void ph_prologue(const P& p) {
    const int gtid = blockIdx.x * NTHR + tid_now(), gth = gridDim.x * NTHR;
    for (int idx = gtid; idx < T * 32; idx += gth) { const int t = idx >> 5, i = idx & 31;
        const float inv = (float)(1.0 / pow(10000.0, (double)(2 * i) / 64.0)); const float ang = (float)p.pos[t] * inv;
        p.cs[idx] = (float)cos((double)ang); p.sn[idx] = (float)sin((double)ang); }
    for (size_t i = gtid; i < (size_t)DEPTH * T * PLE / 4; i += gth) { const f32x4 v = ((const f32x4*)p.pin)[i]; u32x2 o = {cvt_pk_bf16(v[0], v[1]), cvt_pk_bf16(v[2], v[3])}; ((u32x2*)p.Pb)[i] = o; }
    ph_rows<0>(p, 0);
}

struct SchedBr { const char* Ya; const char* Yb; const char* Yc; const char* W; int c, G;
    __device__ __forceinline__ bool next(int i, ge::Unit& u) const { const int tile = (i / 3) * G + c; if (tile >= 256) return false; u.g = i % 3; ge::tile_order(tile, 64, 4, u.pm, u.pn); return true; }
    __device__ __forceinline__ const char* aptr(const ge::Unit& u) const { return (u.g == 0 ? Ya : u.g == 1 ? Yb : Yc) + (size_t)u.pm * 256 * 512 * 2; }
    __device__ __forceinline__ const char* bptr(const ge::Unit& u) const { return W + ((size_t)u.g * 1024 + u.pn * 256) * 512 * 2; } };
struct EpiBr { const bf16_t* Hp; float* Mt; bf16_t* Mgb;
    __device__ __forceinline__ void operator()(const ge::Acc& acc, const ge::Unit& u, int wr, int wc, int fr, int fq) const {
        const int row0 = u.pm * 256 + wr * 64 + fr, col0 = u.pn * 256 + wc * 32 + 8 * fq;
#pragma unroll
        for (int ai = 0; ai < 2; ++ai)
#pragma unroll
            for (int m = 0; m < 4; ++m) { asm volatile("" ::: "memory"); const int row = row0 + ai * 128 + m * 16;
#pragma unroll
                for (int bj = 0; bj < 2; ++bj) { const int col = col0 + bj * 128;
                    const u32x4 gt = *(const u32x4*)(Hp + (size_t)row * HW + H_GTA + u.g * 1024 + col);
                    f32x4 v0 = acc[ai][bj][m][0], v1 = acc[ai][bj][m][1];
                    v0[0] *= bflo(gt[0]); v0[1] *= bfhi(gt[0]); v0[2] *= bflo(gt[1]); v0[3] *= bfhi(gt[1]); v1[0] *= bflo(gt[2]); v1[1] *= bfhi(gt[2]); v1[2] *= bflo(gt[3]); v1[3] *= bfhi(gt[3]);
                    float* mp = Mt + (size_t)row * D + col;
                    if (u.g > 0) { v0 += *(const f32x4*)mp; v1 += *(const f32x4*)(mp + 4); }
                    if (u.g < 2) { *(f32x4*)mp = v0; *(f32x4*)(mp + 4) = v1; }
                    else { u32x4 o = {cvt_pk_bf16(v0[0], v0[1]), cvt_pk_bf16(v0[2], v0[3]), cvt_pk_bf16(v1[0], v1[1]), cvt_pk_bf16(v1[2], v1[3])}; *(u32x4*)(Mgb + (size_t)row * D + col) = o; } } }
    } };
struct SchedT4 { const char* A; const char* B; int lda2, ldb2, c, G;
    __device__ __forceinline__ bool next(int i, ge::Unit& u) const { const int L = i * G + c; if (L >= 256) return false; u.g = 0; ge::tile_order(L, 64, 4, u.pm, u.pn); return true; }
    __device__ __forceinline__ const char* aptr(const ge::Unit& u) const { return A + (size_t)u.pm * lda2; }
    __device__ __forceinline__ const char* bptr(const ge::Unit& u) const { return B + (size_t)u.pn * ldb2; } };
struct EpiRes { const float* X; float* Z;
    __device__ __forceinline__ void operator()(const ge::Acc& acc, const ge::Unit& u, int wr, int wc, int fr, int fq) const {
        const int row0 = u.pm * 256 + wr * 64 + fr, col0 = u.pn * 256 + wc * 32 + 8 * fq;
#pragma unroll
        for (int ai = 0; ai < 2; ++ai)
#pragma unroll
            for (int m = 0; m < 4; ++m) { asm volatile("" ::: "memory"); const size_t o = (size_t)(row0 + ai * 128 + m * 16) * D + col0;
#pragma unroll
                for (int bj = 0; bj < 2; ++bj) { const f32x4 x0 = *(const f32x4*)(X + o + bj * 128), x1 = *(const f32x4*)(X + o + bj * 128 + 4);
                    *(f32x4*)(Z + o + bj * 128) = x0 * DN_ALPHA + acc[ai][bj][m][0]; *(f32x4*)(Z + o + bj * 128 + 4) = x1 * DN_ALPHA + acc[ai][bj][m][1]; } }
    } };
struct EpiU { bf16_t* Ub;
    __device__ __forceinline__ void operator()(const ge::Acc& acc, const ge::Unit& u, int wr, int wc, int fr, int fq) const {
        const int row0 = u.pm * 256 + wr * 64 + fr, col0 = u.pn * 256 + wc * 32 + 8 * fq;
#pragma unroll
        for (int ai = 0; ai < 2; ++ai)
#pragma unroll
            for (int m = 0; m < 4; ++m) { const size_t o = (size_t)(row0 + ai * 128 + m * 16) * D + col0;
#pragma unroll
                for (int bj = 0; bj < 2; ++bj) { const f32x4 v0 = acc[ai][bj][m][0], v1 = acc[ai][bj][m][1];
                    u32x4 w = {cvt_pk_bf16(v0[0], v0[1]), cvt_pk_bf16(v0[2], v0[3]), cvt_pk_bf16(v1[0], v1[1]), cvt_pk_bf16(v1[2], v1[3])}; *(u32x4*)(Ub + o + bj * 128) = w; } }
    } };
struct EpiPle { const float* X; float* Z; const bf16_t* Ub; const float* bias;
    __device__ __forceinline__ void operator()(const ge::Acc& acc, const ge::Unit& u, int wr, int wc, int fr, int fq) const {
        const int row0 = u.pm * 256 + wr * 64 + fr, col0 = u.pn * 256 + wc * 32 + 8 * fq;
        f32x4 bv[2][2];
#pragma unroll
        for (int bj = 0; bj < 2; ++bj) { bv[bj][0] = *(const f32x4*)(bias + col0 + bj * 128); bv[bj][1] = *(const f32x4*)(bias + col0 + bj * 128 + 4); }
#pragma unroll
        for (int ai = 0; ai < 2; ++ai)
#pragma unroll
            for (int m = 0; m < 4; ++m) { asm volatile("" ::: "memory"); const size_t o = (size_t)(row0 + ai * 128 + m * 16) * D + col0;
#pragma unroll
                for (int bj = 0; bj < 2; ++bj) { const f32x4 x0 = *(const f32x4*)(X + o + bj * 128), x1 = *(const f32x4*)(X + o + bj * 128 + 4); const u32x4 uu = *(const u32x4*)(Ub + o + bj * 128);
                    f32x4 g0 = acc[ai][bj][m][0] + bv[bj][0], g1 = acc[ai][bj][m][1] + bv[bj][1];
#pragma unroll
                    for (int j = 0; j < 4; ++j) { g0[j] = 1.f / (1.f + __expf(-g0[j])); g1[j] = 1.f / (1.f + __expf(-g1[j])); }
                    f32x4 u0 = {bflo(uu[0]), bfhi(uu[0]), bflo(uu[1]), bfhi(uu[1])}, u1 = {bflo(uu[2]), bfhi(uu[2]), bflo(uu[3]), bfhi(uu[3])};
                    *(f32x4*)(Z + o + bj * 128) = x0 * DN_ALPHA + g0 * u0; *(f32x4*)(Z + o + bj * 128 + 4) = x1 * DN_ALPHA + g1 * u1; } }
    } };

__device__ __forceinline__ void moe_table(LAS unsigned char* lds, const int* cnt) {
    LAS int* te = (LAS int*)(lds + 131072); LAS int* tr = te + 256; LAS int* cl = tr + 256; LAS int* nt = cl + 64;
    __syncthreads();
    if (tid_now() < 64) cl[tid_now()] = cnt[tid_now()];
    __syncthreads();
    if (tid_now() == 0) { int n = 0; for (int e = 0; e < NE; ++e) for (int r = 0; r < cl[e]; r += 256) { te[n] = e; tr[n] = r; ++n; } nt[0] = n; }
    __syncthreads();
}
struct SchedM1 { const char* Xb; const char* W; const int* lists; LAS int* te; int c, G;
    __device__ __forceinline__ bool next(int i, ge::Unit& u) const { const int L = i * G + c; if (L >= 2 * te[576]) return false; u.pm = L >> 1; u.pn = L & 1; u.g = te[u.pm]; return true; }
    __device__ __forceinline__ int arow(const ge::Unit& u, int r) const { const int n = te[512 + u.g], idx = min(te[256 + u.pm] + r, n - 1); return lists[u.g * LCAP + idx] >> 1; }
    __device__ __forceinline__ const char* aptr(const ge::Unit&) const { return Xb; }
    __device__ __forceinline__ const char* bptr(const ge::Unit& u) const { return W + ((size_t)u.g * 512 + u.pn * 256) * D * 2; } };
struct EpiM1 { bf16_t* Hbuf;
    __device__ __forceinline__ void operator()(const ge::Acc& acc, const ge::Unit& u, int wr, int wc, int fr, int fq) const {
#pragma unroll
        for (int ai = 0; ai < 2; ++ai)
#pragma unroll
            for (int m = 0; m < 4; ++m) { const int row = ai * 128 + wr * 64 + m * 16 + fr;
                float h[8];
#pragma unroll
                for (int n = 0; n < 2; ++n)
#pragma unroll
                    for (int j = 0; j < 4; ++j) { const float g = acc[ai][0][m][n][j], uu = acc[ai][1][m][n][j]; h[4 * n + j] = g / (1.f + __expf(-g)) * uu; }
                u32x4 o = {cvt_pk_bf16(h[0], h[1]), cvt_pk_bf16(h[2], h[3]), cvt_pk_bf16(h[4], h[5]), cvt_pk_bf16(h[6], h[7])};
                *(u32x4*)(Hbuf + ((size_t)u.pm * 256 + row) * EH + u.pn * 128 + wc * 32 + 8 * fq) = o; }
    } };
struct SchedM2 { const char* Hb; const char* W; LAS int* te; int c, G;
    __device__ __forceinline__ bool next(int i, ge::Unit& u) const { const int L = i * G + c; if (L >= 4 * te[576]) return false; u.pm = L >> 2; u.pn = L & 3; u.g = te[u.pm]; return true; }
    __device__ __forceinline__ const char* aptr(const ge::Unit& u) const { return Hb + (size_t)u.pm * 256 * EH * 2; }
    __device__ __forceinline__ const char* bptr(const ge::Unit& u) const { return W + ((size_t)u.g * D + u.pn * 256) * EH * 2; } };
struct EpiM2 { bf16_t* Ys; const int* lists; LAS int* te;
    __device__ __forceinline__ void operator()(const ge::Acc& acc, const ge::Unit& u, int wr, int wc, int fr, int fq) const {
        const int r0 = te[256 + u.pm], n = te[512 + u.g];
#pragma unroll
        for (int ai = 0; ai < 2; ++ai)
#pragma unroll
            for (int m = 0; m < 4; ++m) { const int row = r0 + ai * 128 + wr * 64 + m * 16 + fr;
                if (row < n) { const int a = lists[u.g * LCAP + row];
#pragma unroll
                    for (int bj = 0; bj < 2; ++bj) { const f32x4 v0 = acc[ai][bj][m][0], v1 = acc[ai][bj][m][1];
                        u32x4 o = {cvt_pk_bf16(v0[0], v0[1]), cvt_pk_bf16(v0[2], v0[3]), cvt_pk_bf16(v1[0], v1[1]), cvt_pk_bf16(v1[2], v1[3])};
                        *(u32x4*)(Ys + (size_t)a * D + u.pn * 256 + bj * 128 + wc * 32 + 8 * fq) = o; } } }
    } };

#define XB_TMO      128
#define XB_XCNT(j)  (256  + 64 * (j))
#define XB_XSUB(j)  (1280 + 64 * (j))
#define XB_XGEN(j)  (2304 + 64 * (j))
#define XB_TOP      3328
#define XB_TOPGEN   3392
#define XCD_BAR_WORDS 3456
#define XB_SPIN_CAP (1u << 18)

__device__ __forceinline__ unsigned xb_ld(unsigned* p)              { return __hip_atomic_load(p, __ATOMIC_RELAXED, __HIP_MEMORY_SCOPE_AGENT); }
__device__ __forceinline__ unsigned xb_add(unsigned* p, unsigned v) { return __hip_atomic_fetch_add(p, v, __ATOMIC_RELAXED, __HIP_MEMORY_SCOPE_AGENT); }
__device__ __forceinline__ unsigned xb_xcc_id() { return (unsigned)__builtin_amdgcn_s_getreg((3 << 11) | 20) & 0xFu; }
#define XB_SPIN(cond, bar) do { unsigned _sp = 0; while (cond) { __builtin_amdgcn_s_sleep(1); \
    if ((++_sp & 255u) == 0u) { if (xb_ld(&(bar)[XB_TMO])) break; if (_sp > XB_SPIN_CAP) { atomicAdd(&(bar)[XB_TMO], 1u); break; } } } } while (0)

struct XcdBarrier {
    unsigned* bar; unsigned x;
    volatile LAS unsigned* st;
};

__device__ __forceinline__ XcdBarrier xcd_barrier_post(unsigned* bar, volatile LAS unsigned* st) {
    XcdBarrier b; b.bar = bar; b.x = xb_xcc_id(); b.st = st;
    if (threadIdx.x == 0) (void)xb_add(&bar[XB_XCNT(b.x)], 1u);
    return b;
}
__device__ __forceinline__ void xcd_barrier_complete(unsigned* bar, unsigned x, unsigned& nloc, unsigned& nx) {
    const unsigned G = gridDim.x * gridDim.y * gridDim.z;
    unsigned sum, cnt, mine, sp = 0u;
    for (;;) {
        sum = 0u; cnt = 0u; mine = 0u;
#pragma unroll
        for (unsigned j = 0; j < 16; ++j) { const unsigned c = xb_ld(&bar[XB_XCNT(j)]); sum += c; cnt += (c > 0u) ? 1u : 0u; mine = (j == x) ? c : mine; }
        if (sum == G) break;
        __builtin_amdgcn_s_sleep(1);
        if ((++sp & 255u) == 0u) { if (xb_ld(&bar[XB_TMO])) break; if (sp > XB_SPIN_CAP) { atomicAdd(&bar[XB_TMO], 1u); break; } }
    }
    nloc = mine > 0u ? mine : 1u; nx = cnt > 0u ? cnt : 1u;
}

__device__ __forceinline__ void xcd_barrier(const XcdBarrier& b) {
    asm volatile("s_waitcnt vmcnt(0)" ::: "memory");
    __syncthreads();
    if (threadIdx.x == 0) {
        unsigned* bar = b.bar;
        __builtin_amdgcn_s_waitcnt(0);
        unsigned nloc = b.st[0], nx = b.st[1];
        if (nloc == 0u) { xcd_barrier_complete(bar, b.x, nloc, nx); b.st[0] = nloc; b.st[1] = nx; }
        const unsigned old = xb_add(&bar[XB_XSUB(b.x)], 1u);
        const unsigned gen = old / nloc;
        if (old + 1u == (gen + 1u) * nloc) {
            __builtin_amdgcn_fence(__ATOMIC_RELEASE, "agent");
            asm volatile("s_waitcnt vmcnt(0)" ::: "memory");
            const unsigned og = xb_add(&bar[XB_TOP], 1u);
            const unsigned tg = og / nx;
            if (og + 1u == (tg + 1u) * nx) xb_add(&bar[XB_TOPGEN], 1u);
            else XB_SPIN(xb_ld(&bar[XB_TOPGEN]) == tg, bar);
            __builtin_amdgcn_fence(__ATOMIC_ACQUIRE, "agent");
            xb_add(&bar[XB_XGEN(b.x)], 1u);
            asm volatile("s_waitcnt vmcnt(0)" ::: "memory");
        } else {
            XB_SPIN(xb_ld(&bar[XB_XGEN(b.x)]) == gen, bar);
            __builtin_amdgcn_fence(__ATOMIC_ACQUIRE, "agent");
            asm volatile("s_waitcnt vmcnt(0)" ::: "memory");
        }
    }
    __syncthreads();
}

enum { PH_PRO = 0, PH_CONV, PH_IN, PH_PREP_Q, PH_PREP_K, PH_PREP_V, PH_PREP_G, PH_ATT, PH_FIN, PH_BR, PH_WO, PH_LN1, PH_M1, PH_M2, PH_LN2, PH_PLE, PH_LN3 };
template <int PH> __global__ __launch_bounds__(NTHR, 2) void k_ph(P p, int layer) {
    extern __shared__ __attribute__((aligned(16))) unsigned char smem[];
    LAS unsigned char* lds = (LAS unsigned char*)smem;
    tid_setup();
    const int c = blockIdx.x, G = gridDim.x;
    if constexpr (PH == PH_PRO) ph_prologue(p);
    if constexpr (PH == PH_CONV) ph_convert(lds, p, layer);
    if constexpr (PH == PH_IN) { const MegaP m = mk_mega(p); SchedIn S{(const char*)m.Xb, (const char*)m.Wb_in, (const char*)m.Wb_gv, c, G, 0}; EpiIn<2> E{m.Hp, m.GVt, m.ssq_q, m.ssq_kv}; ge::gemm_stream<EpiIn<2>, SchedIn, false>(lds, D, D, D, S, E); }
    if constexpr (PH == PH_PREP_Q) { const MlaP q = mk_mla(p); SchedMla<0> S{(const char*)(q.Hp + H_CQ), (const char*)q.Wb_uq, c, G}; EpiMla<0> E{q}; ge::gemm_stream<EpiMla<0>, SchedMla<0>, false>(lds, 256, HW, 256, S, E); }
    if constexpr (PH == PH_PREP_K) { const MlaP q = mk_mla(p); SchedMla<1> S{(const char*)(q.Hp + H_CKV), (const char*)q.Wb_uk, (c + 64) % G, G}; EpiMla<1> E{q}; ge::gemm_stream<EpiMla<1>, SchedMla<1>, false>(lds, 256, HW, 256, S, E); }
    if constexpr (PH == PH_PREP_V) { const MlaP q = mk_mla(p); SchedMla<2> S{(const char*)q.Wb_uv, (const char*)(q.Hp + H_CKV), (c + 192) % G, G}; EpiMla<2> E{q}; ge::gemm_stream<EpiMla<2>, SchedMla<2>, false>(lds, 256, 256, HW, S, E); }
    if constexpr (PH == PH_PREP_G) { { const MegaP m = mk_mega(p); SchedIn S{(const char*)m.Xb, (const char*)m.Wb_in, (const char*)m.Wb_gv, (c + 128) % G, G, 1}; EpiIn<0> E{m.Hp, m.GVt, m.ssq_q, m.ssq_kv}; ge::gemm_stream<EpiIn<0>, SchedIn, false>(lds, D, D, D, S, E); } const MlaP q = mk_mla(p); kr_phase(q, c * NTHR + tid_now(), G * NTHR); const GlaP g = mk_gla(p, layer); gla_g1(lds, g, c, G); }
    if constexpr (PH == PH_ATT) { const GlaP g = mk_gla(p, layer); gla_g2(g, c); __syncthreads(); const MlaP q = mk_mla(p); attn_phase(lds, q, c); }
    if constexpr (PH == PH_FIN) { const GlaP g = mk_gla(p, layer); gla_g3(lds, g, c, G); conv_phase(g, c * NTHR + tid_now(), G * NTHR); attn_combine_bf16(g, c * NTHR + tid_now(), G * NTHR); }
    if constexpr (PH == PH_BR) { SchedBr S{(const char*)p.Yab, (const char*)p.Ybb, (const char*)p.Ycb, (const char*)p.Wb_br, c, G}; EpiBr E{p.Hp, p.Z, p.Mgb}; ge::gemm_stream<EpiBr, SchedBr, false>(lds, 512, 512, 512, S, E); }
    if constexpr (PH == PH_WO) { SchedT4 S{(const char*)p.Mgb, (const char*)p.Wb_o, 256 * D * 2, 256 * D * 2, c, G}; EpiRes E{p.X, p.Z}; ge::gemm_stream<EpiRes, SchedT4, false>(lds, D, D, D, S, E); }
    if constexpr (PH == PH_LN1) ph_ln1_router(p, layer);
    if constexpr (PH == PH_M1) { moe_table(lds, p.cnt + layer * 64); LAS int* te = (LAS int*)(lds + 131072);
        SchedM1 S{(const char*)p.Xb, (const char*)p.Wb_gu, p.lists, te, c, G}; EpiM1 E{p.Hbuf}; ge::gemm_stream<EpiM1, SchedM1, true>(lds, D, D, D, S, E); }
    if constexpr (PH == PH_M2) { moe_table(lds, p.cnt + layer * 64); LAS int* te = (LAS int*)(lds + 131072);
        SchedM2 S{(const char*)p.Hbuf, (const char*)p.Wb_d, te, c, G}; EpiM2 E{p.Ys, p.lists, te}; ge::gemm_stream<EpiM2, SchedM2, false>(lds, EH, EH, EH, S, E); }
    if constexpr (PH == PH_LN2) ph_rows<2>(p, layer);
    if constexpr (PH == PH_PLE) {
        { SchedT4 S{(const char*)(p.Pb + (size_t)layer * T * PLE), (const char*)p.Wb_pu, 256 * PLE * 2, 256 * PLE * 2, c, G}; EpiU E{p.Ub}; ge::gemm_stream<EpiU, SchedT4, false>(lds, PLE, PLE, PLE, S, E); }
        { SchedT4 S{(const char*)p.Xb, (const char*)p.Wb_pg, 256 * D * 2, 256 * D * 2, c, G}; EpiPle E{p.X, p.Z, p.Ub, p.b_pg + layer * D}; ge::gemm_stream<EpiPle, SchedT4, false>(lds, D, D, D, S, E); } }
    if constexpr (PH == PH_LN3) ph_rows<3>(p, layer);
}


typedef const P __attribute__((address_space(4))) CP;
__device__ __forceinline__ P load_params() { CP* q = (CP*)__builtin_amdgcn_kernarg_segment_ptr(); asm volatile("" : "+s"(q)); return *(const P*)q; }
#define GRID_BAR() do { XcdBarrier b_; b_.bar = load_params().bar; b_.x = xb_xcc_id(); b_.st = xbw; xcd_barrier(b_); } while (0)
__global__ __launch_bounds__(NTHR, 2) void k_mega(P p_arg) {
    extern __shared__ __attribute__((aligned(16))) unsigned char smem[];
    LAS unsigned char* lds = (LAS unsigned char*)smem;
    const int G = NBLK;
#define c sgpr_now((int)blockIdx.x)
    volatile LAS unsigned* xbw = (volatile LAS unsigned*)(lds + XBW_OFF);
    tid_setup();
    if (tid_now() < 4) xbw[tid_now()] = 0u;
    __syncthreads();
    (void)xcd_barrier_post(p_arg.bar, xbw);
    { const P p = load_params(); ph_prologue(p); }
    { const P p = load_params(); ph_convert(lds, p, 0); }
    GRID_BAR();
    for (int layer = 0; layer < DEPTH; ++layer) {
        { const P p = load_params(); const MegaP m = mk_mega(p); SchedIn S{(const char*)m.Xb, (const char*)m.Wb_in, (const char*)m.Wb_gv, c, G, 0}; EpiIn<2> E{m.Hp, m.GVt, m.ssq_q, m.ssq_kv}; ge::gemm_stream<EpiIn<2>, SchedIn, false>(lds, D, D, D, S, E); }
        GRID_BAR();
        { const P p = load_params(); const MlaP q = mk_mla(p);
          { SchedMla<0> S{(const char*)(q.Hp + H_CQ), (const char*)q.Wb_uq, c, G}; EpiMla<0> E{q}; ge::gemm_stream<EpiMla<0>, SchedMla<0>, false>(lds, 256, HW, 256, S, E); }
          { SchedMla<1> S{(const char*)(q.Hp + H_CKV), (const char*)q.Wb_uk, (c + 64) % G, G}; EpiMla<1> E{q}; ge::gemm_stream<EpiMla<1>, SchedMla<1>, false>(lds, 256, HW, 256, S, E); }
          { SchedMla<2> S{(const char*)q.Wb_uv, (const char*)(q.Hp + H_CKV), (c + 192) % G, G}; EpiMla<2> E{q}; ge::gemm_stream<EpiMla<2>, SchedMla<2>, false>(lds, 256, 256, HW, S, E); }
          { const MegaP m = mk_mega(p); SchedIn S{(const char*)m.Xb, (const char*)m.Wb_in, (const char*)m.Wb_gv, (c + 128) % G, G, 1}; EpiIn<0> E{m.Hp, m.GVt, m.ssq_q, m.ssq_kv}; ge::gemm_stream<EpiIn<0>, SchedIn, false>(lds, D, D, D, S, E); }
          kr_phase(q, c * NTHR + tid_now(), G * NTHR);
          const GlaP g = mk_gla(p, layer); gla_g1(lds, g, c, G); }
        GRID_BAR();
        { const P p = load_params(); const GlaP g = mk_gla(p, layer); gla_g2(g, c); __syncthreads(); const MlaP q = mk_mla(p); attn_phase(lds, q, c); }
        GRID_BAR();
        { const P p = load_params(); const GlaP g = mk_gla(p, layer); gla_g3(lds, g, c, G); conv_phase(g, c * NTHR + tid_now(), G * NTHR); attn_combine_bf16(g, c * NTHR + tid_now(), G * NTHR); }
        GRID_BAR();
        { const P p = load_params(); SchedBr S{(const char*)p.Yab, (const char*)p.Ybb, (const char*)p.Ycb, (const char*)p.Wb_br, c, G}; EpiBr E{p.Hp, p.Z, p.Mgb}; ge::gemm_stream<EpiBr, SchedBr, false>(lds, 512, 512, 512, S, E); }
        GRID_BAR();
        { const P p = load_params(); SchedT4 S{(const char*)p.Mgb, (const char*)p.Wb_o, 256 * D * 2, 256 * D * 2, c, G}; EpiRes E{p.X, p.Z}; ge::gemm_stream<EpiRes, SchedT4, false>(lds, D, D, D, S, E); }
        GRID_BAR();
        { const P p = load_params(); ph_ln1_router(p, layer); }
        GRID_BAR();
        { const P p = load_params(); moe_table(lds, p.cnt + layer * 64); LAS int* te = (LAS int*)(lds + 131072);
          SchedM1 S{(const char*)p.Xb, (const char*)p.Wb_gu, p.lists, te, c, G}; EpiM1 E{p.Hbuf}; ge::gemm_stream<EpiM1, SchedM1, true>(lds, D, D, D, S, E); }
        GRID_BAR();
        { const P p = load_params(); LAS int* te = (LAS int*)(lds + 131072);
          SchedM2 S{(const char*)p.Hbuf, (const char*)p.Wb_d, te, c, G}; EpiM2 E{p.Ys, p.lists, te}; ge::gemm_stream<EpiM2, SchedM2, false>(lds, EH, EH, EH, S, E); }
        GRID_BAR();
        { const P p = load_params(); ph_rows<2>(p, layer); }
        GRID_BAR();
        { const P p = load_params(); SchedT4 S{(const char*)(p.Pb + (size_t)layer * T * PLE), (const char*)p.Wb_pu, 256 * PLE * 2, 256 * PLE * 2, c, G}; EpiU E{p.Ub}; ge::gemm_stream<EpiU, SchedT4, false>(lds, PLE, PLE, PLE, S, E); }
        { const P p = load_params(); SchedT4 S{(const char*)p.Xb, (const char*)p.Wb_pg, 256 * D * 2, 256 * D * 2, c, G}; EpiPle E{p.X, p.Z, p.Ub, p.b_pg + layer * D}; ge::gemm_stream<EpiPle, SchedT4, false>(lds, D, D, D, S, E); }
        GRID_BAR();
        { const P p = load_params(); ph_rows<3>(p, layer); }
        if (layer + 1 < DEPTH) { { const P p = load_params(); ph_convert(lds, p, layer + 1); } GRID_BAR(); }
    }
#undef c
}

template <int PH> static void launch_ph(const P& p, int layer, hipStream_t st) {
    static bool set = false;
    if (!set) { (void)hipFuncSetAttribute((const void*)k_ph<PH>, hipFuncAttributeMaxDynamicSharedMemorySize, LDS_BYTES); set = true; }
    hipLaunchKernelGGL((k_ph<PH>), dim3(NBLK), dim3(NTHR), LDS_BYTES, st, p, layer);
}
extern "C" void kernel_launch(void* const* d_in, const int* in_sizes, int n_in, void* d_out, int out_size, void* d_ws, size_t ws_size, hipStream_t st) {
    (void)in_sizes; (void)n_in; (void)out_size;
    P p{};
    p.x = (const float*)d_in[0]; p.pin = (const float*)d_in[1]; p.pos = (const int*)d_in[2]; p.ln0_g = (const float*)d_in[3]; p.ln0_b = (const float*)d_in[4];
    p.w_in = (const float*)d_in[5]; p.w_conv = (const float*)d_in[6]; p.w_gg = (const float*)d_in[7]; p.b_gg = (const float*)d_in[8]; p.gla_ng = (const float*)d_in[9];
    p.qn_g = (const float*)d_in[10]; p.kvn_g = (const float*)d_in[11]; p.w_uq = (const float*)d_in[12]; p.w_ukv = (const float*)d_in[13]; p.w_br = (const float*)d_in[14]; p.w_o = (const float*)d_in[15];
    p.ln1_g = (const float*)d_in[16]; p.ln1_b = (const float*)d_in[17]; p.w_grp = (const float*)d_in[18]; p.b_grp = (const float*)d_in[19]; p.w_exp = (const float*)d_in[20]; p.b_exp = (const float*)d_in[21];
    p.w_gate = (const float*)d_in[22]; p.w_up = (const float*)d_in[23]; p.w_down = (const float*)d_in[24]; p.ln2_g = (const float*)d_in[25]; p.ln2_b = (const float*)d_in[26];
    p.w_pg = (const float*)d_in[27]; p.b_pg = (const float*)d_in[28]; p.w_pu = (const float*)d_in[29]; p.ln3_g = (const float*)d_in[30]; p.ln3_b = (const float*)d_in[31];
    p.out = (float*)d_out;
    char* w = (char*)d_ws; size_t off = 0;
    auto alloc = [&](size_t bytes) { void* r = w + off; off += (bytes + 255) & ~(size_t)255; return r; };
    p.bar = (unsigned*)alloc(16384); p.cnt = (int*)alloc(DEPTH * 64 * 4);
    const size_t zero_bytes = off;
    p.X = (float*)alloc((size_t)T * D * 4); p.Z = (float*)alloc((size_t)T * D * 4); p.Xb = (bf16_t*)alloc((size_t)T * D * 2);
    p.cs = (float*)alloc((size_t)T * 32 * 4); p.sn = (float*)alloc((size_t)T * 32 * 4); p.ssq_q = (float*)alloc((size_t)4 * T * 4); p.ssq_kv = (float*)alloc((size_t)4 * T * 4);
    p.Hp = (bf16_t*)alloc((size_t)T * HW * 2); p.GVt = (bf16_t*)alloc((size_t)T * 512 * 2);
    p.Qb = (bf16_t*)alloc((size_t)T * 768 * 2); p.KnImg = (bf16_t*)alloc((size_t)T * 512 * 2); p.VtImg = (bf16_t*)alloc((size_t)T * 512 * 2); p.KrImg = (bf16_t*)alloc((size_t)T * 64 * 2);
    p.MLpart = (float*)alloc((size_t)512 * 256 * 2 * 4);
    p.QE = (bf16_t*)alloc((size_t)T * 256 * 2); p.OI = (float*)alloc((size_t)T * 512 * 4); p.kvT = (float*)alloc((size_t)1024 * 8192 * 4); p.decay = (float*)alloc((size_t)1024 * 64 * 4); p.spT = (bf16_t*)alloc((size_t)1024 * 8192 * 2);
    p.Yab = (bf16_t*)alloc((size_t)T * 512 * 2); p.Ybb = (bf16_t*)alloc((size_t)T * 512 * 2); p.Ycb = (bf16_t*)alloc((size_t)T * 512 * 2); p.Mgb = (bf16_t*)alloc((size_t)T * D * 2);
    p.ew = (float*)alloc((size_t)T * 2 * 4); p.lists = (int*)alloc((size_t)NE * LCAP * 4);
    p.Hbuf = (bf16_t*)alloc((size_t)192 * 256 * EH * 2); p.Ys = (bf16_t*)alloc((size_t)2 * T * D * 2); p.Ub = (bf16_t*)alloc((size_t)T * D * 2); p.Pb = (bf16_t*)alloc((size_t)DEPTH * T * PLE * 2);
    p.Wb_in = (bf16_t*)alloc((size_t)HW * D * 2); p.Wb_gv = (bf16_t*)alloc((size_t)512 * D * 2); p.Wb_uq = (bf16_t*)alloc((size_t)768 * 256 * 2); p.Wb_uk = (bf16_t*)alloc((size_t)512 * 256 * 2); p.Wb_uv = (bf16_t*)alloc((size_t)512 * 256 * 2);
    p.Wb_br = (bf16_t*)alloc((size_t)3 * D * 512 * 2); p.Wb_o = (bf16_t*)alloc((size_t)D * D * 2); p.Wb_gu = (bf16_t*)alloc((size_t)NE * 512 * D * 2); p.Wb_d = (bf16_t*)alloc((size_t)NE * D * EH * 2);
    p.Wb_pg = (bf16_t*)alloc((size_t)D * D * 2); p.Wb_pu = (bf16_t*)alloc((size_t)D * PLE * 2);
    if (off > ws_size) return;
    (void)hipMemsetAsync(d_ws, 0, zero_bytes, st);
#if defined(MULTI_LAUNCH)
    launch_ph<PH_PRO>(p, 0, st);
    for (int i = 0; i < DEPTH; ++i) {
        launch_ph<PH_CONV>(p, i, st); launch_ph<PH_IN>(p, i, st);
        launch_ph<PH_PREP_Q>(p, i, st); launch_ph<PH_PREP_K>(p, i, st); launch_ph<PH_PREP_V>(p, i, st); launch_ph<PH_PREP_G>(p, i, st);
        launch_ph<PH_ATT>(p, i, st); launch_ph<PH_FIN>(p, i, st); launch_ph<PH_BR>(p, i, st); launch_ph<PH_WO>(p, i, st); launch_ph<PH_LN1>(p, i, st);
        launch_ph<PH_M1>(p, i, st); launch_ph<PH_M2>(p, i, st); launch_ph<PH_LN2>(p, i, st); launch_ph<PH_PLE>(p, i, st); launch_ph<PH_LN3>(p, i, st);
    }
#else
    static bool set = false;
    if (!set) { (void)hipFuncSetAttribute((const void*)k_mega, hipFuncAttributeMaxDynamicSharedMemorySize, LDS_BYTES); set = true; }
    hipLaunchKernelGGL(k_mega, dim3(NBLK), dim3(NTHR), LDS_BYTES, st, p);
#endif
}
```

Before: 6.905 ms.

## Carry accumulators across branch GEMMs, lazy softmax rescale, parallel GLA scan, rebalance MLA

The branch-projection GEMM now keeps its accumulator across the three branch tiles (carry) instead of zeroing it and merging in the epilogue, which removes the intermediate fp32 buffer round trip. The MLA attention loop moves to a three-stage buffer with one barrier per iteration and rescales the output only when the running max grows past a threshold. The GLA inter-chunk state scan is split into four segments per block using a two-pass prefix over decay products. MLA up-projection GEMMs are restricted to half the blocks while the GV input GEMM runs on all blocks, and warp reductions switch to ds_bpermute. These changes trade extra complexity for higher risk of numerical or sync bugs, for example in the lazy-rescale threshold and the segmented scan.

```diff
diff --git a/kernel.hip b/kernel.hip
--- a/kernel.hip
+++ b/kernel.hip
@@ -35,6 +35,7 @@
     if ((threadIdx.x & 63) == 0) *(volatile LAS int*)((LAS unsigned char*)smem_tid + WTAB_OFF + 4 * hw) = (int)(threadIdx.x >> 6);
     __syncthreads(); }
 __device__ __forceinline__ int sgpr_now(int v) { asm volatile("" : "+s"(v)); return v; }
+__device__ __forceinline__ float shx(float v, int mask, int lane) { return __int_as_float(__builtin_amdgcn_ds_bpermute((lane ^ mask) << 2, __float_as_int(v))); }
 __device__ __forceinline__ float bf2f(bf16_t b) { return __uint_as_float(((unsigned)b) << 16); }
 __device__ __forceinline__ float bflo(unsigned w) { return __uint_as_float(w << 16); }
 __device__ __forceinline__ float bfhi(unsigned w) { return __uint_as_float(w & 0xffff0000u); }
@@ -46,6 +47,7 @@
 __device__ __forceinline__ int perm32(int rho) { const int n = rho >> 4, i = rho & 15; return 8 * (i >> 2) + 4 * n + (i & 3); }
 struct Unit { int pm, pn, g; };
 typedef f32x4 Acc[2][2][4][2];
+struct NoCarry { __device__ __forceinline__ bool carry(const struct Unit&) const { return false; } };
 
 template <class Epi, class Sched, bool GATHER>
 __device__ __forceinline__ void gemm_stream(LAS unsigned char* lds, const int K, const int lda, const int ldb, const Sched& S, const Epi& E) {
@@ -129,6 +131,7 @@
         { int tz = tid; asm volatile("" : "+v"(tz));
           const int wid2 = tz >> 6, lane2 = tz & 63; E(acc, cur, wid2 >> 2, wid2 & 3, lane2 & 15, lane2 >> 4); }
         if (!has_next) break;
+        if (!S.carry(cur)) {
 #pragma unroll
         for (int a = 0; a < 2; ++a)
 #pragma unroll
@@ -136,7 +139,7 @@
 #pragma unroll
                 for (int m = 0; m < 4; ++m)
 #pragma unroll
-                    for (int n = 0; n < 2; ++n) acc[a][b][m][n] = (f32x4){0.f, 0.f, 0.f, 0.f};
+                    for (int n = 0; n < 2; ++n) acc[a][b][m][n] = (f32x4){0.f, 0.f, 0.f, 0.f}; }
         cur = nxt; cA = nA; cB = nB; ++ui;
         if (GATHER) {
 #pragma unroll
@@ -177,7 +180,7 @@
 struct MapOff { int off; __device__ __forceinline__ int operator()(int s) const { return off + s; } };struct MegaP {
     const float* w_in; bf16_t* Wb_in; bf16_t* Wb_gv; const bf16_t* Xb; bf16_t* Hp; bf16_t* GVt; float* ssq_q; float* ssq_kv;
 };
-struct SchedIn {
+struct SchedIn : ge::NoCarry {
     const char* Xb; const char* Wm; const char* Wg; int c, G, gv;
     __device__ __forceinline__ bool next(int i, ge::Unit& u) const {
         const int L = i * G + c;
@@ -190,7 +193,7 @@
 };
 template <int GV> struct EpiIn {
     bf16_t* Hp; bf16_t* GVt; float* ssq_q; float* ssq_kv;
-    __device__ __forceinline__ void operator()(const ge::Acc& acc, const ge::Unit& u, int wr, int wc, int fr, int fq) const {
+    __device__ __forceinline__ void operator()(ge::Acc& acc, const ge::Unit& u, int wr, int wc, int fr, int fq) const {
         if (GV == 0 || (GV == 2 && u.g == 0)) {
             const int row0 = u.pm * 256 + wr * 64 + fr, col0 = u.pn * 256 + wc * 32 + 8 * fq;
             const bool sg = u.pn >= 12;
@@ -210,7 +213,7 @@
                         *(u32x4*)(rp + bj * 128) = o; }
                     if (u.pn == 10 || u.pn == 11) {
                         float s = (u.pn == 10) ? (sq0 + sq1) : sq0;
-                        s += __shfl_xor(s, 16); s += __shfl_xor(s, 32);
+                        { const int ln = fq * 16 + fr; s += shx(s, 16, ln); s += shx(s, 32, ln); }
                         if (fq == 0) { float* dst = (u.pn == 10 ? ssq_q : ssq_kv); dst[(size_t)wc * T + row] = s; } } }
         } else {
 #pragma unroll
@@ -242,8 +245,9 @@
 __device__ __forceinline__ float rstd4(const float* ssq, int row, float invw) {
     const float s = (ssq[row] + ssq[T + row]) + (ssq[2 * T + row] + ssq[3 * T + row]); return rsqrtf(s * invw + 1e-6f); }
 
-template <int mode> struct SchedMla { const char* A; const char* B; int c, G;
+template <int mode> struct SchedMla : ge::NoCarry { const char* A; const char* B; int c, G;
     __device__ __forceinline__ bool next(int i, ge::Unit& u) const {
+        if (c < 0) return false;
         const int L = i * G + c; u.g = mode;
         if (mode == 0) { if (L >= 192) return false; u.pm = L / 3; u.pn = L % 3; }
         else if (mode == 1) { if (L >= 128) return false; u.pm = L >> 1; u.pn = L & 1; }
@@ -253,7 +257,7 @@
     __device__ __forceinline__ const char* bptr(const ge::Unit& u) const { return mode == 2 ? B + (size_t)u.pn * 256 * HW * 2 : B + (size_t)u.pn * 256 * 256 * 2; }
 };
 template <int MODE> struct EpiMla { MlaP p;
-    __device__ __forceinline__ void operator()(const ge::Acc& acc, const ge::Unit& u, int wr, int wc, int fr, int fq) const {
+    __device__ __forceinline__ void operator()(ge::Acc& acc, const ge::Unit& u, int wr, int wc, int fr, int fq) const {
         if constexpr (MODE == 0) {
 #pragma unroll
             for (int ai = 0; ai < 2; ++ai)
@@ -346,18 +350,22 @@
         __builtin_amdgcn_global_load_lds((const unsigned*)(vtb + (size_t)(j) * 16384 + (wid * 2 + 1) * 1024 + lo), (LAS unsigned*)(lds + _bo + 24576 + (wid * 2 + 1) * 1024), 16, 0, 0); } while (0)
     const int kn_off0 = q * 256, kn_sw = q & 15, kr_off0 = q * 128, kr_sw = (q >> 1) & 7;
     const int vt_sw = (q >> 1) & 7;
+    constexpr float THR = 8.f;
     AT_ISSUE(j0, 0);
+    if (j0 + 1 < j1) AT_ISSUE(j0 + 1, 1);
+    bool first = true;
     for (int j = j0; j < j1; ++j) {
-        const int cur = (j - j0) & 1;
-        if (j + 1 < j1) { AT_ISSUE(j + 1, cur ^ 1); asm volatile("s_waitcnt vmcnt(5)" ::: "memory"); }
-        else { asm volatile("s_waitcnt vmcnt(0)" ::: "memory"); }
+        const int cur = (j - j0) % 3;
+        if (j + 1 < j1) asm volatile("s_waitcnt vmcnt(5)" ::: "memory"); else asm volatile("s_waitcnt vmcnt(0)" ::: "memory");
         __builtin_amdgcn_s_barrier(); asm volatile("" ::: "memory");
+        if (j + 2 < j1) AT_ISSUE(j + 2, (j + 2 - j0) % 3);
         const int jj = j - 4 * b;
         if (!(jj >= 0 && 64 * jj > 32 * wid + 31)) {
             LAS unsigned char* bb = lds + cur * 40960;
+            const float mref = first ? 0.f : m_run;
             f32x16 S0, S1;
 #pragma unroll
-            for (int r = 0; r < 16; ++r) { S0[r] = 0.f; S1[r] = 0.f; }
+            for (int r = 0; r < 16; ++r) { S0[r] = -mref; S1[r] = -mref; }
 #pragma unroll
             for (int s = 0; s < 8; ++s) {
                 const bf16x8 k0 = *(const LAS bf16x8*)(bb + kn_off0 + (((2 * s + hh) ^ kn_sw) << 4));
@@ -383,11 +391,21 @@
 #pragma unroll
             for (int r = 0; r < 16; ++r) mx = fmaxf(mx, S1[r]);
             { auto rr = __builtin_amdgcn_permlane32_swap(__float_as_uint(mx), __float_as_uint(mx), false, false); mx = fmaxf(__uint_as_float(rr[0]), __uint_as_float(rr[1])); }
-            const float mn = fmaxf(m_run, mx), alpha = __builtin_amdgcn_exp2f(m_run - mn);
-            m_run = mn;
+            float alpha = 1.f;
+            if (first || !__all(mx <= THR)) {
+                const float mn = fmaxf(m_run, mref + mx), sh = mn - mref;
+                alpha = __builtin_amdgcn_exp2f(m_run - mn); m_run = mn;
+#pragma unroll
+                for (int r = 0; r < 16; ++r) { S0[r] -= sh; S1[r] -= sh; }
+#pragma unroll
+                for (int d = 0; d < 4; ++d)
+#pragma unroll
+                    for (int r = 0; r < 16; ++r) O[d][r] *= alpha;
+                first = false;
+            }
             float sum = 0.f;
 #pragma unroll
-            for (int r = 0; r < 16; ++r) { S0[r] = __builtin_amdgcn_exp2f(S0[r] - mn); S1[r] = __builtin_amdgcn_exp2f(S1[r] - mn); sum += S0[r] + S1[r]; }
+            for (int r = 0; r < 16; ++r) { S0[r] = __builtin_amdgcn_exp2f(S0[r]); S1[r] = __builtin_amdgcn_exp2f(S1[r]); sum += S0[r] + S1[r]; }
             l_run = l_run * alpha + sum;
             bf16x8 pf[4];
 #pragma unroll
@@ -398,14 +416,12 @@
 #pragma unroll
             for (int d = 0; d < 4; ++d) {
 #pragma unroll
-                for (int r = 0; r < 16; ++r) O[d][r] *= alpha;
-#pragma unroll
                 for (int s2 = 0; s2 < 4; ++s2) {
                     const bf16x8 vf = *(const LAS bf16x8*)(bb + 24576 + (d * 32 + q) * 128 + (((2 * s2 + hh) ^ vt_sw) << 4));
                     O[d] = __builtin_amdgcn_mfma_f32_32x32x16_bf16(vf, pf[s2], O[d], 0, 0, 0); } }
         }
-        asm volatile("" ::: "memory"); __builtin_amdgcn_s_barrier(); asm volatile("" ::: "memory");
-    }
+    }
+    asm volatile("" ::: "memory"); __builtin_amdgcn_s_barrier(); asm volatile("" ::: "memory");
 #undef AT_ISSUE
     { auto rr = __builtin_amdgcn_permlane32_swap(__float_as_uint(l_run), __float_as_uint(l_run), false, false); l_run = __uint_as_float(rr[0]) + __uint_as_float(rr[1]); }
     float* op = p.Opart + ((size_t)slot * 256 + wid * 32 + q) * 128 + 4 * hh;
@@ -523,17 +539,31 @@
         __syncthreads();
     }
 }
-__device__ __forceinline__ void gla_g2(const GlaP& p, int c) {
-    if (tid_now() >= 128) return;
-    const int idx = c * 128 + tid_now(), h = idx >> 13, ed = idx & 8191, d = idx & 63;
-    float st = 0.f;
-    for (int n0 = 0; n0 < 256; n0 += 8) {
-        float kv[8], dc[8];
-#pragma unroll
-        for (int k = 0; k < 8; ++k) { const size_t u = (size_t)(n0 + k) * 4 + h; kv[k] = p.kvT[u * 8192 + ed]; dc[k] = p.decay[u * 64 + d]; }
-#pragma unroll
-        for (int k = 0; k < 8; ++k) { const size_t u = (size_t)(n0 + k) * 4 + h; p.spT[u * 8192 + ed] = (bf16_t)(cvt_pk_bf16(st, 0.f) & 0xffffu); st = fmaf(dc[k], st, kv[k]); }
-    }
+__device__ __forceinline__ void gla_g2(LAS unsigned char* lds, const GlaP& p, int c) {
+    const int tid = tid_now(), el = tid & 127, seg = tid >> 7;
+    const int idx = c * 128 + el, h = idx >> 13, ed = idx & 8191, d = idx & 63;
+    LAS float* segS = (LAS float*)lds; LAS float* segD = (LAS float*)(lds + 2048);
+    float st = 0.f, dp = 1.f;
+    for (int n0 = seg * 64; n0 < seg * 64 + 64; n0 += 16) {
+        float kv[16], dc[16];
+#pragma unroll
+        for (int k = 0; k < 16; ++k) { const size_t u = (size_t)(n0 + k) * 4 + h; kv[k] = p.kvT[u * 8192 + ed]; dc[k] = p.decay[u * 64 + d]; }
+#pragma unroll
+        for (int k = 0; k < 16; ++k) { st = fmaf(dc[k], st, kv[k]); dp *= dc[k]; }
+    }
+    __syncthreads();
+    segS[seg * 128 + el] = st; segD[seg * 128 + el] = dp;
+    __syncthreads();
+    st = 0.f;
+    for (int s2 = 0; s2 < seg; ++s2) st = fmaf(segD[s2 * 128 + el], st, segS[s2 * 128 + el]);
+    for (int n0 = seg * 64; n0 < seg * 64 + 64; n0 += 16) {
+        float kv[16], dc[16];
+#pragma unroll
+        for (int k = 0; k < 16; ++k) { const size_t u = (size_t)(n0 + k) * 4 + h; kv[k] = p.kvT[u * 8192 + ed]; dc[k] = p.decay[u * 64 + d]; }
+#pragma unroll
+        for (int k = 0; k < 16; ++k) { const size_t u = (size_t)(n0 + k) * 4 + h; p.spT[u * 8192 + ed] = (bf16_t)(cvt_pk_bf16(st, 0.f) & 0xffffu); st = fmaf(dc[k], st, kv[k]); }
+    }
+    __syncthreads();
 }
 __device__ __forceinline__ void gla_g3(LAS unsigned char* lds, const GlaP& p, int c, int G) {
     const int tid = tid_now(), wid = __builtin_amdgcn_readfirstlane(tid >> 6), lane = tid & 63, l31 = lane & 31, hh = lane >> 5;
@@ -674,9 +704,9 @@
     __syncthreads();
 }
 
-__device__ __forceinline__ float wsum(float v) {
-#pragma unroll
-    for (int o = 32; o > 0; o >>= 1) v += __shfl_xor(v, o);
+__device__ __forceinline__ float wsum(float v, int lane) {
+#pragma unroll
+    for (int o = 32; o > 0; o >>= 1) v += shx(v, o, lane);
     return v; }
 template <int MODE>
 __device__ __forceinline__ void ph_rows(const P& p, int layer) {
@@ -700,11 +730,11 @@
         float s = 0.f;
 #pragma unroll
         for (int i = 0; i < 4; ++i) s += (v[i][0] + v[i][1]) + (v[i][2] + v[i][3]);
-        const float mu = wsum(s) * (1.f / D);
+        const float mu = wsum(s, lane) * (1.f / D);
         float q = 0.f;
 #pragma unroll
         for (int i = 0; i < 4; ++i) { v[i] = v[i] - mu; q += (v[i][0] * v[i][0] + v[i][1] * v[i][1]) + (v[i][2] * v[i][2] + v[i][3] * v[i][3]); }
-        const float rs = rsqrtf(wsum(q) * (1.f / D) + 1e-5f);
+        const float rs = rsqrtf(wsum(q, lane) * (1.f / D) + 1e-5f);
 #pragma unroll
         for (int i = 0; i < 4; ++i) { v[i] = v[i] * rs * gg[i] + bb[i];
             *(f32x4*)(outf + (size_t)row * D + 256 * i + 4 * lane) = v[i];
@@ -723,7 +753,7 @@
                     gl[4] = fmaf(xv, b[0], gl[4]); gl[5] = fmaf(xv, b[1], gl[5]); gl[6] = fmaf(xv, b[2], gl[6]); gl[7] = fmaf(xv, b[3], gl[7]); }
             float mx = -INFINITY; int gt = 0;
 #pragma unroll
-            for (int g = 0; g < 8; ++g) { gl[g] = wsum(gl[g]) + p.b_grp[layer * 8 + g]; if (gl[g] > mx) { mx = gl[g]; gt = g; } }
+            for (int g = 0; g < 8; ++g) { gl[g] = wsum(gl[g], lane) + p.b_grp[layer * 8 + g]; if (gl[g] > mx) { mx = gl[g]; gt = g; } }
             gt = __builtin_amdgcn_readfirstlane(gt);
             float sum = 0.f;
 #pragma unroll
@@ -740,7 +770,7 @@
                     el[4] = fmaf(xv, b[0], el[4]); el[5] = fmaf(xv, b[1], el[5]); el[6] = fmaf(xv, b[2], el[6]); el[7] = fmaf(xv, b[3], el[7]); }
             float v1 = -INFINITY, v2 = -INFINITY; int i1 = 0, i2 = 0;
 #pragma unroll
-            for (int e = 0; e < 8; ++e) { const float vv = wsum(el[e]) + p.b_exp[layer * 64 + gt * 8 + e];
+            for (int e = 0; e < 8; ++e) { const float vv = wsum(el[e], lane) + p.b_exp[layer * 64 + gt * 8 + e];
                 if (vv > v1) { v2 = v1; i2 = i1; v1 = vv; i1 = e; } else if (vv > v2) { v2 = vv; i2 = e; } }
             if (lane == 0) { const float e2 = expf(v2 - v1), w1 = pg / (1.f + e2), w2 = pg * e2 / (1.f + e2);
                 const int ea = gt * 8 + i1, eb = gt * 8 + i2; int* cn = p.cnt + layer * 64;
@@ -754,11 +784,11 @@
 __device__ __forceinline__ void wsum8(float (&x)[8], int lane) {
     float y[4], z[2], w;
 #pragma unroll
-    for (int k = 0; k < 4; ++k) { const bool hi = lane & 32; const float snd = hi ? x[k] : x[k + 4], keep = hi ? x[k + 4] : x[k]; y[k] = keep + __shfl_xor(snd, 32); }
-#pragma unroll
-    for (int k = 0; k < 2; ++k) { const bool hi = lane & 16; const float snd = hi ? y[k] : y[k + 2], keep = hi ? y[k + 2] : y[k]; z[k] = keep + __shfl_xor(snd, 16); }
-    { const bool hi = lane & 8; const float snd = hi ? z[0] : z[1], keep = hi ? z[1] : z[0]; w = keep + __shfl_xor(snd, 8); }
-    w += __shfl_xor(w, 4); w += __shfl_xor(w, 2); w += __shfl_xor(w, 1);
+    for (int k = 0; k < 4; ++k) { const bool hi = lane & 32; const float snd = hi ? x[k] : x[k + 4], keep = hi ? x[k + 4] : x[k]; y[k] = keep + shx(snd, 32, lane); }
+#pragma unroll
+    for (int k = 0; k < 2; ++k) { const bool hi = lane & 16; const float snd = hi ? y[k] : y[k + 2], keep = hi ? y[k + 2] : y[k]; z[k] = keep + shx(snd, 16, lane); }
+    { const bool hi = lane & 8; const float snd = hi ? z[0] : z[1], keep = hi ? z[1] : z[0]; w = keep + shx(snd, 8, lane); }
+    w += shx(w, 4, lane); w += shx(w, 2, lane); w += shx(w, 1, lane);
 #pragma unroll
     for (int k = 0; k < 8; ++k) x[k] = __int_as_float(__builtin_amdgcn_readlane(__float_as_int(w), (k >> 2) * 32 + ((k >> 1) & 1) * 16 + (k & 1) * 8));
 }
@@ -779,11 +809,11 @@
             float s = 0.f;
 #pragma unroll
             for (int i = 0; i < 4; ++i) s += (v[r][i][0] + v[r][i][1]) + (v[r][i][2] + v[r][i][3]);
-            const float mu = wsum(s) * (1.f / D);
+            const float mu = wsum(s, lane) * (1.f / D);
             float q = 0.f;
 #pragma unroll
             for (int i = 0; i < 4; ++i) { v[r][i] = v[r][i] - mu; q += (v[r][i][0] * v[r][i][0] + v[r][i][1] * v[r][i][1]) + (v[r][i][2] * v[r][i][2] + v[r][i][3] * v[r][i][3]); }
-            const float rs = rsqrtf(wsum(q) * (1.f / D) + 1e-5f);
+            const float rs = rsqrtf(wsum(q, lane) * (1.f / D) + 1e-5f);
 #pragma unroll
             for (int i = 0; i < 4; ++i) { const f32x4 gg = *(const f32x4*)(gp + 256 * i + 4 * lane), bb = *(const f32x4*)(bp + 256 * i + 4 * lane);
                 v[r][i] = v[r][i] * rs * gg + bb;
@@ -846,12 +876,13 @@
     ph_rows<0>(p, 0);
 }
 
-struct SchedBr { const char* Ya; const char* Yb; const char* Yc; const char* W; int c, G;
+struct SchedBr { __device__ __forceinline__ bool carry(const ge::Unit& u) const { return u.g < 2; }
+    const char* Ya; const char* Yb; const char* Yc; const char* W; int c, G;
     __device__ __forceinline__ bool next(int i, ge::Unit& u) const { const int tile = (i / 3) * G + c; if (tile >= 256) return false; u.g = i % 3; ge::tile_order(tile, 64, 4, u.pm, u.pn); return true; }
     __device__ __forceinline__ const char* aptr(const ge::Unit& u) const { return (u.g == 0 ? Ya : u.g == 1 ? Yb : Yc) + (size_t)u.pm * 256 * 512 * 2; }
     __device__ __forceinline__ const char* bptr(const ge::Unit& u) const { return W + ((size_t)u.g * 1024 + u.pn * 256) * 512 * 2; } };
-struct EpiBr { const bf16_t* Hp; float* Mt; bf16_t* Mgb;
-    __device__ __forceinline__ void operator()(const ge::Acc& acc, const ge::Unit& u, int wr, int wc, int fr, int fq) const {
+struct EpiBr { const bf16_t* Hp; bf16_t* Mgb;
+    __device__ __forceinline__ void operator()(ge::Acc& acc, const ge::Unit& u, int wr, int wc, int fr, int fq) const {
         const int row0 = u.pm * 256 + wr * 64 + fr, col0 = u.pn * 256 + wc * 32 + 8 * fq;
 #pragma unroll
         for (int ai = 0; ai < 2; ++ai)
@@ -860,19 +891,21 @@
 #pragma unroll
                 for (int bj = 0; bj < 2; ++bj) { const int col = col0 + bj * 128;
                     const u32x4 gt = *(const u32x4*)(Hp + (size_t)row * HW + H_GTA + u.g * 1024 + col);
-                    f32x4 v0 = acc[ai][bj][m][0], v1 = acc[ai][bj][m][1];
-                    v0[0] *= bflo(gt[0]); v0[1] *= bfhi(gt[0]); v0[2] *= bflo(gt[1]); v0[3] *= bfhi(gt[1]); v1[0] *= bflo(gt[2]); v1[1] *= bfhi(gt[2]); v1[2] *= bflo(gt[3]); v1[3] *= bfhi(gt[3]);
-                    float* mp = Mt + (size_t)row * D + col;
-                    if (u.g > 0) { v0 += *(const f32x4*)mp; v1 += *(const f32x4*)(mp + 4); }
-                    if (u.g < 2) { *(f32x4*)mp = v0; *(f32x4*)(mp + 4) = v1; }
-                    else { u32x4 o = {cvt_pk_bf16(v0[0], v0[1]), cvt_pk_bf16(v0[2], v0[3]), cvt_pk_bf16(v1[0], v1[1]), cvt_pk_bf16(v1[2], v1[3])}; *(u32x4*)(Mgb + (size_t)row * D + col) = o; } } }
+                    f32x4 s0 = {bflo(gt[0]), bfhi(gt[0]), bflo(gt[1]), bfhi(gt[1])}, s1 = {bflo(gt[2]), bfhi(gt[2]), bflo(gt[3]), bfhi(gt[3])};
+                    if (u.g < 2) { const u32x4 gn = *(const u32x4*)(Hp + (size_t)row * HW + H_GTA + (u.g + 1) * 1024 + col);
+                        f32x4 d0 = {bflo(gn[0]), bfhi(gn[0]), bflo(gn[1]), bfhi(gn[1])}, d1 = {bflo(gn[2]), bfhi(gn[2]), bflo(gn[3]), bfhi(gn[3])};
+#pragma unroll
+                        for (int j = 0; j < 4; ++j) { s0[j] = s0[j] / d0[j]; s1[j] = s1[j] / d1[j]; } }
+                    acc[ai][bj][m][0] = acc[ai][bj][m][0] * s0; acc[ai][bj][m][1] = acc[ai][bj][m][1] * s1;
+                    if (u.g == 2) { const f32x4 v0 = acc[ai][bj][m][0], v1 = acc[ai][bj][m][1];
+                        u32x4 o = {cvt_pk_bf16(v0[0], v0[1]), cvt_pk_bf16(v0[2], v0[3]), cvt_pk_bf16(v1[0], v1[1]), cvt_pk_bf16(v1[2], v1[3])}; *(u32x4*)(Mgb + (size_t)row * D + col) = o; } } }
     } };
-struct SchedT4 { const char* A; const char* B; int lda2, ldb2, c, G;
+struct SchedT4 : ge::NoCarry { const char* A; const char* B; int lda2, ldb2, c, G;
     __device__ __forceinline__ bool next(int i, ge::Unit& u) const { const int L = i * G + c; if (L >= 256) return false; u.g = 0; ge::tile_order(L, 64, 4, u.pm, u.pn); return true; }
     __device__ __forceinline__ const char* aptr(const ge::Unit& u) const { return A + (size_t)u.pm * lda2; }
     __device__ __forceinline__ const char* bptr(const ge::Unit& u) const { return B + (size_t)u.pn * ldb2; } };
 struct EpiRes { const float* X; float* Z;
-    __device__ __forceinline__ void operator()(const ge::Acc& acc, const ge::Unit& u, int wr, int wc, int fr, int fq) const {
+    __device__ __forceinline__ void operator()(ge::Acc& acc, const ge::Unit& u, int wr, int wc, int fr, int fq) const {
         const int row0 = u.pm * 256 + wr * 64 + fr, col0 = u.pn * 256 + wc * 32 + 8 * fq;
 #pragma unroll
         for (int ai = 0; ai < 2; ++ai)
@@ -883,7 +916,7 @@
                     *(f32x4*)(Z + o + bj * 128) = x0 * DN_ALPHA + acc[ai][bj][m][0]; *(f32x4*)(Z + o + bj * 128 + 4) = x1 * DN_ALPHA + acc[ai][bj][m][1]; } }
     } };
 struct EpiU { bf16_t* Ub;
-    __device__ __forceinline__ void operator()(const ge::Acc& acc, const ge::Unit& u, int wr, int wc, int fr, int fq) const {
+    __device__ __forceinline__ void operator()(ge::Acc& acc, const ge::Unit& u, int wr, int wc, int fr, int fq) const {
         const int row0 = u.pm * 256 + wr * 64 + fr, col0 = u.pn * 256 + wc * 32 + 8 * fq;
 #pragma unroll
         for (int ai = 0; ai < 2; ++ai)
@@ -894,7 +927,7 @@
                     u32x4 w = {cvt_pk_bf16(v0[0], v0[1]), cvt_pk_bf16(v0[2], v0[3]), cvt_pk_bf16(v1[0], v1[1]), cvt_pk_bf16(v1[2], v1[3])}; *(u32x4*)(Ub + o + bj * 128) = w; } }
     } };
 struct EpiPle { const float* X; float* Z; const bf16_t* Ub; const float* bias;
-    __device__ __forceinline__ void operator()(const ge::Acc& acc, const ge::Unit& u, int wr, int wc, int fr, int fq) const {
+    __device__ __forceinline__ void operator()(ge::Acc& acc, const ge::Unit& u, int wr, int wc, int fr, int fq) const {
         const int row0 = u.pm * 256 + wr * 64 + fr, col0 = u.pn * 256 + wc * 32 + 8 * fq;
         f32x4 bv[2][2];
 #pragma unroll
@@ -920,13 +953,13 @@
     if (tid_now() == 0) { int n = 0; for (int e = 0; e < NE; ++e) for (int r = 0; r < cl[e]; r += 256) { te[n] = e; tr[n] = r; ++n; } nt[0] = n; }
     __syncthreads();
 }
-struct SchedM1 { const char* Xb; const char* W; const int* lists; LAS int* te; int c, G;
+struct SchedM1 : ge::NoCarry { const char* Xb; const char* W; const int* lists; LAS int* te; int c, G;
     __device__ __forceinline__ bool next(int i, ge::Unit& u) const { const int L = i * G + c; if (L >= 2 * te[576]) return false; u.pm = L >> 1; u.pn = L & 1; u.g = te[u.pm]; return true; }
     __device__ __forceinline__ int arow(const ge::Unit& u, int r) const { const int n = te[512 + u.g], idx = min(te[256 + u.pm] + r, n - 1); return lists[u.g * LCAP + idx] >> 1; }
     __device__ __forceinline__ const char* aptr(const ge::Unit&) const { return Xb; }
     __device__ __forceinline__ const char* bptr(const ge::Unit& u) const { return W + ((size_t)u.g * 512 + u.pn * 256) * D * 2; } };
 struct EpiM1 { bf16_t* Hbuf;
-    __device__ __forceinline__ void operator()(const ge::Acc& acc, const ge::Unit& u, int wr, int wc, int fr, int fq) const {
+    __device__ __forceinline__ void operator()(ge::Acc& acc, const ge::Unit& u, int wr, int wc, int fr, int fq) const {
 #pragma unroll
         for (int ai = 0; ai < 2; ++ai)
 #pragma unroll
@@ -939,12 +972,12 @@
                 u32x4 o = {cvt_pk_bf16(h[0], h[1]), cvt_pk_bf16(h[2], h[3]), cvt_pk_bf16(h[4], h[5]), cvt_pk_bf16(h[6], h[7])};
                 *(u32x4*)(Hbuf + ((size_t)u.pm * 256 + row) * EH + u.pn * 128 + wc * 32 + 8 * fq) = o; }
     } };
-struct SchedM2 { const char* Hb; const char* W; LAS int* te; int c, G;
+struct SchedM2 : ge::NoCarry { const char* Hb; const char* W; LAS int* te; int c, G;
     __device__ __forceinline__ bool next(int i, ge::Unit& u) const { const int L = i * G + c; if (L >= 4 * te[576]) return false; u.pm = L >> 2; u.pn = L & 3; u.g = te[u.pm]; return true; }
     __device__ __forceinline__ const char* aptr(const ge::Unit& u) const { return Hb + (size_t)u.pm * 256 * EH * 2; }
     __device__ __forceinline__ const char* bptr(const ge::Unit& u) const { return W + ((size_t)u.g * D + u.pn * 256) * EH * 2; } };
 struct EpiM2 { bf16_t* Ys; const int* lists; LAS int* te;
-    __device__ __forceinline__ void operator()(const ge::Acc& acc, const ge::Unit& u, int wr, int wc, int fr, int fq) const {
+    __device__ __forceinline__ void operator()(ge::Acc& acc, const ge::Unit& u, int wr, int wc, int fr, int fq) const {
         const int r0 = te[256 + u.pm], n = te[512 + u.g];
 #pragma unroll
         for (int ai = 0; ai < 2; ++ai)
@@ -1033,24 +1066,24 @@
     const int c = blockIdx.x, G = gridDim.x;
     if constexpr (PH == PH_PRO) ph_prologue(p);
     if constexpr (PH == PH_CONV) ph_convert(lds, p, layer);
-    if constexpr (PH == PH_IN) { const MegaP m = mk_mega(p); SchedIn S{(const char*)m.Xb, (const char*)m.Wb_in, (const char*)m.Wb_gv, c, G, 0}; EpiIn<2> E{m.Hp, m.GVt, m.ssq_q, m.ssq_kv}; ge::gemm_stream<EpiIn<2>, SchedIn, false>(lds, D, D, D, S, E); }
-    if constexpr (PH == PH_PREP_Q) { const MlaP q = mk_mla(p); SchedMla<0> S{(const char*)(q.Hp + H_CQ), (const char*)q.Wb_uq, c, G}; EpiMla<0> E{q}; ge::gemm_stream<EpiMla<0>, SchedMla<0>, false>(lds, 256, HW, 256, S, E); }
-    if constexpr (PH == PH_PREP_K) { const MlaP q = mk_mla(p); SchedMla<1> S{(const char*)(q.Hp + H_CKV), (const char*)q.Wb_uk, (c + 64) % G, G}; EpiMla<1> E{q}; ge::gemm_stream<EpiMla<1>, SchedMla<1>, false>(lds, 256, HW, 256, S, E); }
-    if constexpr (PH == PH_PREP_V) { const MlaP q = mk_mla(p); SchedMla<2> S{(const char*)q.Wb_uv, (const char*)(q.Hp + H_CKV), (c + 192) % G, G}; EpiMla<2> E{q}; ge::gemm_stream<EpiMla<2>, SchedMla<2>, false>(lds, 256, 256, HW, S, E); }
-    if constexpr (PH == PH_PREP_G) { { const MegaP m = mk_mega(p); SchedIn S{(const char*)m.Xb, (const char*)m.Wb_in, (const char*)m.Wb_gv, (c + 128) % G, G, 1}; EpiIn<0> E{m.Hp, m.GVt, m.ssq_q, m.ssq_kv}; ge::gemm_stream<EpiIn<0>, SchedIn, false>(lds, D, D, D, S, E); } const MlaP q = mk_mla(p); kr_phase(q, c * NTHR + tid_now(), G * NTHR); const GlaP g = mk_gla(p, layer); gla_g1(lds, g, c, G); }
-    if constexpr (PH == PH_ATT) { const GlaP g = mk_gla(p, layer); gla_g2(g, c); __syncthreads(); const MlaP q = mk_mla(p); attn_phase(lds, q, c); }
+    if constexpr (PH == PH_IN) { const MegaP m = mk_mega(p); SchedIn S{{}, (const char*)m.Xb, (const char*)m.Wb_in, (const char*)m.Wb_gv, c, G, 0}; EpiIn<2> E{m.Hp, m.GVt, m.ssq_q, m.ssq_kv}; ge::gemm_stream<EpiIn<2>, SchedIn, false>(lds, D, D, D, S, E); }
+    if constexpr (PH == PH_PREP_Q) { const MlaP q = mk_mla(p); SchedMla<0> S{{}, (const char*)(q.Hp + H_CQ), (const char*)q.Wb_uq, c, G}; EpiMla<0> E{q}; ge::gemm_stream<EpiMla<0>, SchedMla<0>, false>(lds, 256, HW, 256, S, E); }
+    if constexpr (PH == PH_PREP_K) { const MlaP q = mk_mla(p); SchedMla<1> S{{}, (const char*)(q.Hp + H_CKV), (const char*)q.Wb_uk, (c + 64) % G, G}; EpiMla<1> E{q}; ge::gemm_stream<EpiMla<1>, SchedMla<1>, false>(lds, 256, HW, 256, S, E); }
+    if constexpr (PH == PH_PREP_V) { const MlaP q = mk_mla(p); SchedMla<2> S{{}, (const char*)q.Wb_uv, (const char*)(q.Hp + H_CKV), (c + 192) % G, G}; EpiMla<2> E{q}; ge::gemm_stream<EpiMla<2>, SchedMla<2>, false>(lds, 256, 256, HW, S, E); }
+    if constexpr (PH == PH_PREP_G) { { const MegaP m = mk_mega(p); SchedIn S{{}, (const char*)m.Xb, (const char*)m.Wb_in, (const char*)m.Wb_gv, (c + 128) % G, G, 1}; EpiIn<0> E{m.Hp, m.GVt, m.ssq_q, m.ssq_kv}; ge::gemm_stream<EpiIn<0>, SchedIn, false>(lds, D, D, D, S, E); } const MlaP q = mk_mla(p); kr_phase(q, c * NTHR + tid_now(), G * NTHR); const GlaP g = mk_gla(p, layer); gla_g1(lds, g, c, G); }
+    if constexpr (PH == PH_ATT) { const GlaP g = mk_gla(p, layer); gla_g2(lds, g, c); const MlaP q = mk_mla(p); attn_phase(lds, q, c); }
     if constexpr (PH == PH_FIN) { const GlaP g = mk_gla(p, layer); gla_g3(lds, g, c, G); conv_phase(g, c * NTHR + tid_now(), G * NTHR); attn_combine_bf16(g, c * NTHR + tid_now(), G * NTHR); }
-    if constexpr (PH == PH_BR) { SchedBr S{(const char*)p.Yab, (const char*)p.Ybb, (const char*)p.Ycb, (const char*)p.Wb_br, c, G}; EpiBr E{p.Hp, p.Z, p.Mgb}; ge::gemm_stream<EpiBr, SchedBr, false>(lds, 512, 512, 512, S, E); }
-    if constexpr (PH == PH_WO) { SchedT4 S{(const char*)p.Mgb, (const char*)p.Wb_o, 256 * D * 2, 256 * D * 2, c, G}; EpiRes E{p.X, p.Z}; ge::gemm_stream<EpiRes, SchedT4, false>(lds, D, D, D, S, E); }
+    if constexpr (PH == PH_BR) { SchedBr S{(const char*)p.Yab, (const char*)p.Ybb, (const char*)p.Ycb, (const char*)p.Wb_br, c, G}; EpiBr E{p.Hp, p.Mgb}; ge::gemm_stream<EpiBr, SchedBr, false>(lds, 512, 512, 512, S, E); }
+    if constexpr (PH == PH_WO) { SchedT4 S{{}, (const char*)p.Mgb, (const char*)p.Wb_o, 256 * D * 2, 256 * D * 2, c, G}; EpiRes E{p.X, p.Z}; ge::gemm_stream<EpiRes, SchedT4, false>(lds, D, D, D, S, E); }
     if constexpr (PH == PH_LN1) ph_ln1_router(p, layer);
     if constexpr (PH == PH_M1) { moe_table(lds, p.cnt + layer * 64); LAS int* te = (LAS int*)(lds + 131072);
-        SchedM1 S{(const char*)p.Xb, (const char*)p.Wb_gu, p.lists, te, c, G}; EpiM1 E{p.Hbuf}; ge::gemm_stream<EpiM1, SchedM1, true>(lds, D, D, D, S, E); }
+        SchedM1 S{{}, (const char*)p.Xb, (const char*)p.Wb_gu, p.lists, te, c, G}; EpiM1 E{p.Hbuf}; ge::gemm_stream<EpiM1, SchedM1, true>(lds, D, D, D, S, E); }
     if constexpr (PH == PH_M2) { moe_table(lds, p.cnt + layer * 64); LAS int* te = (LAS int*)(lds + 131072);
-        SchedM2 S{(const char*)p.Hbuf, (const char*)p.Wb_d, te, c, G}; EpiM2 E{p.Ys, p.lists, te}; ge::gemm_stream<EpiM2, SchedM2, false>(lds, EH, EH, EH, S, E); }
+        SchedM2 S{{}, (const char*)p.Hbuf, (const char*)p.Wb_d, te, c, G}; EpiM2 E{p.Ys, p.lists, te}; ge::gemm_stream<EpiM2, SchedM2, false>(lds, EH, EH, EH, S, E); }
     if constexpr (PH == PH_LN2) ph_rows<2>(p, layer);
     if constexpr (PH == PH_PLE) {
-        { SchedT4 S{(const char*)(p.Pb + (size_t)layer * T * PLE), (const char*)p.Wb_pu, 256 * PLE * 2, 256 * PLE * 2, c, G}; EpiU E{p.Ub}; ge::gemm_stream<EpiU, SchedT4, false>(lds, PLE, PLE, PLE, S, E); }
-        { SchedT4 S{(const char*)p.Xb, (const char*)p.Wb_pg, 256 * D * 2, 256 * D * 2, c, G}; EpiPle E{p.X, p.Z, p.Ub, p.b_pg + layer * D}; ge::gemm_stream<EpiPle, SchedT4, false>(lds, D, D, D, S, E); } }
+        { SchedT4 S{{}, (const char*)(p.Pb + (size_t)layer * T * PLE), (const char*)p.Wb_pu, 256 * PLE * 2, 256 * PLE * 2, c, G}; EpiU E{p.Ub}; ge::gemm_stream<EpiU, SchedT4, false>(lds, PLE, PLE, PLE, S, E); }
+        { SchedT4 S{{}, (const char*)p.Xb, (const char*)p.Wb_pg, 256 * D * 2, 256 * D * 2, c, G}; EpiPle E{p.X, p.Z, p.Ub, p.b_pg + layer * D}; ge::gemm_stream<EpiPle, SchedT4, false>(lds, D, D, D, S, E); } }
     if constexpr (PH == PH_LN3) ph_rows<3>(p, layer);
 }
 
@@ -1072,36 +1105,36 @@
     { const P p = load_params(); ph_convert(lds, p, 0); }
     GRID_BAR();
     for (int layer = 0; layer < DEPTH; ++layer) {
-        { const P p = load_params(); const MegaP m = mk_mega(p); SchedIn S{(const char*)m.Xb, (const char*)m.Wb_in, (const char*)m.Wb_gv, c, G, 0}; EpiIn<2> E{m.Hp, m.GVt, m.ssq_q, m.ssq_kv}; ge::gemm_stream<EpiIn<2>, SchedIn, false>(lds, D, D, D, S, E); }
+        { const P p = load_params(); const MegaP m = mk_mega(p); SchedIn S{{}, (const char*)m.Xb, (const char*)m.Wb_in, (const char*)m.Wb_gv, c, G, 0}; EpiIn<2> E{m.Hp, m.GVt, m.ssq_q, m.ssq_kv}; ge::gemm_stream<EpiIn<2>, SchedIn, false>(lds, D, D, D, S, E); }
         GRID_BAR();
         { const P p = load_params(); const MlaP q = mk_mla(p);
-          { SchedMla<0> S{(const char*)(q.Hp + H_CQ), (const char*)q.Wb_uq, c, G}; EpiMla<0> E{q}; ge::gemm_stream<EpiMla<0>, SchedMla<0>, false>(lds, 256, HW, 256, S, E); }
-          { SchedMla<1> S{(const char*)(q.Hp + H_CKV), (const char*)q.Wb_uk, (c + 64) % G, G}; EpiMla<1> E{q}; ge::gemm_stream<EpiMla<1>, SchedMla<1>, false>(lds, 256, HW, 256, S, E); }
-          { SchedMla<2> S{(const char*)q.Wb_uv, (const char*)(q.Hp + H_CKV), (c + 192) % G, G}; EpiMla<2> E{q}; ge::gemm_stream<EpiMla<2>, SchedMla<2>, false>(lds, 256, 256, HW, S, E); }
-          { const MegaP m = mk_mega(p); SchedIn S{(const char*)m.Xb, (const char*)m.Wb_in, (const char*)m.Wb_gv, (c + 128) % G, G, 1}; EpiIn<0> E{m.Hp, m.GVt, m.ssq_q, m.ssq_kv}; ge::gemm_stream<EpiIn<0>, SchedIn, false>(lds, D, D, D, S, E); }
+          { SchedMla<0> S{{}, (const char*)(q.Hp + H_CQ), (const char*)q.Wb_uq, (c >= 128 ? c - 128 : -1), 128}; EpiMla<0> E{q}; ge::gemm_stream<EpiMla<0>, SchedMla<0>, false>(lds, 256, HW, 256, S, E); }
+          { SchedMla<1> S{{}, (const char*)(q.Hp + H_CKV), (const char*)q.Wb_uk, (c >= 128 ? c - 128 : -1), 128}; EpiMla<1> E{q}; ge::gemm_stream<EpiMla<1>, SchedMla<1>, false>(lds, 256, HW, 256, S, E); }
+          { SchedMla<2> S{{}, (const char*)q.Wb_uv, (const char*)(q.Hp + H_CKV), (c >= 128 ? c - 128 : -1), 128}; EpiMla<2> E{q}; ge::gemm_stream<EpiMla<2>, SchedMla<2>, false>(lds, 256, 256, HW, S, E); }
+          { const MegaP m = mk_mega(p); SchedIn S{{}, (const char*)m.Xb, (const char*)m.Wb_in, (const char*)m.Wb_gv, c, G, 1}; EpiIn<0> E{m.Hp, m.GVt, m.ssq_q, m.ssq_kv}; ge::gemm_stream<EpiIn<0>, SchedIn, false>(lds, D, D, D, S, E); }
           kr_phase(q, c * NTHR + tid_now(), G * NTHR);
           const GlaP g = mk_gla(p, layer); gla_g1(lds, g, c, G); }
         GRID_BAR();
-        { const P p = load_params(); const GlaP g = mk_gla(p, layer); gla_g2(g, c); __syncthreads(); const MlaP q = mk_mla(p); attn_phase(lds, q, c); }
+        { const P p = load_params(); const GlaP g = mk_gla(p, layer); gla_g2(lds, g, c); const MlaP q = mk_mla(p); attn_phase(lds, q, c); }
         GRID_BAR();
         { const P p = load_params(); const GlaP g = mk_gla(p, layer); gla_g3(lds, g, c, G); conv_phase(g, c * NTHR + tid_now(), G * NTHR); attn_combine_bf16(g, c * NTHR + tid_now(), G * NTHR); }
         GRID_BAR();
-        { const P p = load_params(); SchedBr S{(const char*)p.Yab, (const char*)p.Ybb, (const char*)p.Ycb, (const char*)p.Wb_br, c, G}; EpiBr E{p.Hp, p.Z, p.Mgb}; ge::gemm_stream<EpiBr, SchedBr, false>(lds, 512, 512, 512, S, E); }
+        { const P p = load_params(); SchedBr S{(const char*)p.Yab, (const char*)p.Ybb, (const char*)p.Ycb, (const char*)p.Wb_br, c, G}; EpiBr E{p.Hp, p.Mgb}; ge::gemm_stream<EpiBr, SchedBr, false>(lds, 512, 512, 512, S, E); }
         GRID_BAR();
-        { const P p = load_params(); SchedT4 S{(const char*)p.Mgb, (const char*)p.Wb_o, 256 * D * 2, 256 * D * 2, c, G}; EpiRes E{p.X, p.Z}; ge::gemm_stream<EpiRes, SchedT4, false>(lds, D, D, D, S, E); }
+        { const P p = load_params(); SchedT4 S{{}, (const char*)p.Mgb, (const char*)p.Wb_o, 256 * D * 2, 256 * D * 2, c, G}; EpiRes E{p.X, p.Z}; ge::gemm_stream<EpiRes, SchedT4, false>(lds, D, D, D, S, E); }
         GRID_BAR();
         { const P p = load_params(); ph_ln1_router(p, layer); }
         GRID_BAR();
         { const P p = load_params(); moe_table(lds, p.cnt + layer * 64); LAS int* te = (LAS int*)(lds + 131072);
-          SchedM1 S{(const char*)p.Xb, (const char*)p.Wb_gu, p.lists, te, c, G}; EpiM1 E{p.Hbuf}; ge::gemm_stream<EpiM1, SchedM1, true>(lds, D, D, D, S, E); }
+          SchedM1 S{{}, (const char*)p.Xb, (const char*)p.Wb_gu, p.lists, te, c, G}; EpiM1 E{p.Hbuf}; ge::gemm_stream<EpiM1, SchedM1, true>(lds, D, D, D, S, E); }
         GRID_BAR();
         { const P p = load_params(); LAS int* te = (LAS int*)(lds + 131072);
-          SchedM2 S{(const char*)p.Hbuf, (const char*)p.Wb_d, te, c, G}; EpiM2 E{p.Ys, p.lists, te}; ge::gemm_stream<EpiM2, SchedM2, false>(lds, EH, EH, EH, S, E); }
+          SchedM2 S{{}, (const char*)p.Hbuf, (const char*)p.Wb_d, te, c, G}; EpiM2 E{p.Ys, p.lists, te}; ge::gemm_stream<EpiM2, SchedM2, false>(lds, EH, EH, EH, S, E); }
         GRID_BAR();
         { const P p = load_params(); ph_rows<2>(p, layer); }
         GRID_BAR();
-        { const P p = load_params(); SchedT4 S{(const char*)(p.Pb + (size_t)layer * T * PLE), (const char*)p.Wb_pu, 256 * PLE * 2, 256 * PLE * 2, c, G}; EpiU E{p.Ub}; ge::gemm_stream<EpiU, SchedT4, false>(lds, PLE, PLE, PLE, S, E); }
-        { const P p = load_params(); SchedT4 S{(const char*)p.Xb, (const char*)p.Wb_pg, 256 * D * 2, 256 * D * 2, c, G}; EpiPle E{p.X, p.Z, p.Ub, p.b_pg + layer * D}; ge::gemm_stream<EpiPle, SchedT4, false>(lds, D, D, D, S, E); }
+        { const P p = load_params(); SchedT4 S{{}, (const char*)(p.Pb + (size_t)layer * T * PLE), (const char*)p.Wb_pu, 256 * PLE * 2, 256 * PLE * 2, c, G}; EpiU E{p.Ub}; ge::gemm_stream<EpiU, SchedT4, false>(lds, PLE, PLE, PLE, S, E); }
+        { const P p = load_params(); SchedT4 S{{}, (const char*)p.Xb, (const char*)p.Wb_pg, 256 * D * 2, 256 * D * 2, c, G}; EpiPle E{p.X, p.Z, p.Ub, p.b_pg + layer * D}; ge::gemm_stream<EpiPle, SchedT4, false>(lds, D, D, D, S, E); }
         GRID_BAR();
         { const P p = load_params(); ph_rows<3>(p, layer); }
         if (layer + 1 < DEPTH) { { const P p = load_params(); ph_convert(lds, p, layer + 1); } GRID_BAR(); }
```

New measurement: 6.654 ms. -3.6%, faster.
